# Kernel tuning notes

Hardware: AMD Instinct MI355X
Metric: run time of the kernel (lower is better)

The kernel has to match this reference:

```python
"""One inference step of a chunk-causal streaming encoder layer stack (DEPTH layers).

Each layer: macaron half-step SwiGLU FFN -> parallel head groups (differential attention
group A + forgetting attention group B) behind ONE combined input projection and ONE output
projection -> macaron half-step SwiGLU FFN -> final RMSNorm. 16 learned meta tokens are
prepended to new streams (group i) and dropped from y_prompt.

Inputs
  x_prompt      (BATCH, SEQ, D_MODEL)          first SEQ frames of BATCH new streams
  x_sample      (DEC_BATCH, DEC_SEQ, D_MODEL)  next frames of DEC_BATCH running streams
  cache_a_k     (DEPTH, DEC_BATCH, PAST_LEN, A_HEADS, 2, HEAD_DIM)  diff-attn keys (k1,k2), normed + rotary
  cache_a_v     (DEPTH, DEC_BATCH, PAST_LEN, A_HEADS, 2*HEAD_DIM)   diff-attn values
  cache_b_k     (DEPTH, DEC_BATCH, PAST_LEN, B_HEADS, HEAD_DIM)     forgetting-attn keys (normed)
  cache_b_v     (DEPTH, DEC_BATCH, PAST_LEN, B_HEADS, HEAD_DIM)     forgetting-attn values
  cache_b_logf  (DEPTH, DEC_BATCH, PAST_LEN, B_HEADS)               per-row log forget values
  meta_tokens   (N_META, D_MODEL) and per-layer weights stacked on a leading DEPTH axis.

Output tuple
  (y_prompt (BATCH, SEQ, D_MODEL),
   y_sample (DEC_BATCH, DEC_SEQ, D_MODEL),
   new_a_k_prompt (DEPTH, BATCH, N_META+SEQ, A_HEADS, 2, HEAD_DIM),
   new_a_v_prompt (DEPTH, BATCH, N_META+SEQ, A_HEADS, 2*HEAD_DIM),
   new_b_k_prompt (DEPTH, BATCH, N_META+SEQ, B_HEADS, HEAD_DIM),
   new_b_v_prompt (DEPTH, BATCH, N_META+SEQ, B_HEADS, HEAD_DIM),
   new_b_logf_prompt (DEPTH, BATCH, N_META+SEQ, B_HEADS),
   new_a_k_sample (DEPTH, DEC_BATCH, DEC_SEQ, A_HEADS, 2, HEAD_DIM),
   new_a_v_sample (DEPTH, DEC_BATCH, DEC_SEQ, A_HEADS, 2*HEAD_DIM),
   new_b_k_sample (DEPTH, DEC_BATCH, DEC_SEQ, B_HEADS, HEAD_DIM),
   new_b_v_sample (DEPTH, DEC_BATCH, DEC_SEQ, B_HEADS, HEAD_DIM),
   new_b_logf_sample (DEPTH, DEC_BATCH, DEC_SEQ, B_HEADS))
"""
import math, functools
import jax, jax.numpy as jnp
from jax import lax

D_MODEL = 2048
BATCH = 4
SEQ = 8192
DEPTH = 1
DEC_BATCH = 32
DEC_SEQ = 64
PAST_LEN = 2048

CHUNK = 64
N_META = 16
Q_BLOCK = 128
HEAD_DIM = 128
A_HEADS = 4
A_VDIM = 2 * HEAD_DIM
B_HEADS = 8
ROPE_DIM = HEAD_DIM // 4
ROPE_THETA = 500000.0
D_FF = 5632
EPS = 1e-6
FORGET_BIAS = 2.0
NEG = -1e30
A_Q = A_HEADS * 2 * HEAD_DIM
A_V = A_HEADS * A_VDIM
B_QK = B_HEADS * HEAD_DIM
N_IN = 2 * A_Q + A_V + 3 * B_QK + B_HEADS
SPLITS = (A_Q, 2 * A_Q, 2 * A_Q + A_V, 2 * A_Q + A_V + B_QK,
          2 * A_Q + A_V + 2 * B_QK, 2 * A_Q + A_V + 3 * B_QK)


def _rmsnorm(x, g):
    xf = x.astype(jnp.float32)
    y = xf * lax.rsqrt(jnp.mean(xf * xf, axis=-1, keepdims=True) + EPS)
    return (y * g.astype(jnp.float32)).astype(x.dtype)


def _swiglu(h, w1, w3, w2):
    return (jax.nn.silu(h @ w1) * (h @ w3)) @ w2


def _rope(x, pos):
    half = ROPE_DIM // 2
    inv = jnp.power(ROPE_THETA, -jnp.arange(half, dtype=jnp.float32) * 2.0 / ROPE_DIM)
    ang = pos.astype(jnp.float32)[:, None] * inv[None, :]
    shape = (1, ang.shape[0]) + (1,) * (x.ndim - 3) + (half,)
    cos = jnp.cos(ang).reshape(shape)
    sin = jnp.sin(ang).reshape(shape)
    xr = x[..., :ROPE_DIM].astype(jnp.float32)
    x1, x2 = xr[..., :half], xr[..., half:]
    rot = jnp.concatenate([x1 * cos - x2 * sin, x2 * cos + x1 * sin], axis=-1)
    return jnp.concatenate([rot.astype(x.dtype), x[..., ROPE_DIM:]], axis=-1)


def _chunk_id(r):
    return jnp.where(r < N_META, -1, (r - N_META) // CHUNK)


def _project(h, pos, w_in, b_f, g_qa, g_ka, g_qb, g_kb):
    bsz, t = h.shape[:2]
    qa, ka, va, qb, kb, vb, fb = jnp.split(h @ w_in, SPLITS, axis=-1)
    qa = _rope(_rmsnorm(qa.reshape(bsz, t, A_HEADS, 2, HEAD_DIM), g_qa), pos)
    ka = _rope(_rmsnorm(ka.reshape(bsz, t, A_HEADS, 2, HEAD_DIM), g_ka), pos)
    va = va.reshape(bsz, t, A_HEADS, A_VDIM)
    qb = _rmsnorm(qb.reshape(bsz, t, B_HEADS, HEAD_DIM), g_qb)
    kb = _rmsnorm(kb.reshape(bsz, t, B_HEADS, HEAD_DIM), g_kb)
    vb = vb.reshape(bsz, t, B_HEADS, HEAD_DIM)
    logf = jax.nn.log_sigmoid((fb + b_f).astype(jnp.float32))
    return qa, ka, va, qb, kb, vb, logf


def _diff_attn(qa, ka, va, mask, lam):
    s = jnp.einsum('bqhmd,bkhmd->bhmqk', qa, ka).astype(jnp.float32) * (HEAD_DIM ** -0.5)
    p = jax.nn.softmax(jnp.where(mask, s, NEG), axis=-1)
    p = p[:, :, 0] - lam * p[:, :, 1]
    return jnp.einsum('bhqk,bkhe->bqhe', p.astype(va.dtype), va)


def _fox_attn(qb, kb, vb, cq, ck, mask):
    s = jnp.einsum('bqhd,bkhd->bhqk', qb, kb).astype(jnp.float32) * (HEAD_DIM ** -0.5)
    s = s + (jnp.transpose(cq, (0, 2, 1))[..., :, None] - jnp.transpose(ck, (0, 2, 1))[..., None, :])
    p = jax.nn.softmax(jnp.where(mask, s, NEG), axis=-1)
    return jnp.einsum('bhqk,bkhe->bqhe', p.astype(vb.dtype), vb)


def _mix_prompt(h, lam, w_in, b_f, g_qa, g_ka, g_qb, g_kb):
    bsz, L = h.shape[:2]
    qa, ka, va, qb, kb, vb, logf = _project(h, jnp.arange(L), w_in, b_f, g_qa, g_ka, g_qb, g_kb)
    c = jnp.cumsum(logf, axis=1)
    n_blk = -(-L // Q_BLOCK)
    Lp = n_blk * Q_BLOCK

    def to_blocks(a):
        a = jnp.pad(a, [(0, 0), (0, Lp - L)] + [(0, 0)] * (a.ndim - 2))
        return jnp.moveaxis(a.reshape((bsz, n_blk, Q_BLOCK) + a.shape[2:]), 1, 0)

    krow = jnp.arange(L)
    kchunk = _chunk_id(krow)

    def block(args):
        qa_b, qb_b, cq_b, start = args
        qrow = start + jnp.arange(Q_BLOCK)
        mask_a = kchunk[None, :] <= _chunk_id(qrow)[:, None]
        mask_b = krow[None, :] <= qrow[:, None]
        return (_diff_attn(qa_b, ka, va, mask_a, lam),
                _fox_attn(qb_b, kb, vb, cq_b, c, mask_b))

    starts = jnp.arange(n_blk) * Q_BLOCK
    oa, ob = lax.map(block, (to_blocks(qa), to_blocks(qb), to_blocks(c), starts))

    def from_blocks(o):
        return jnp.moveaxis(o, 0, 1).reshape((bsz, Lp) + o.shape[3:])[:, :L]

    return from_blocks(oa), from_blocks(ob), (ka, va, kb, vb, logf)


def _mix_sample(h, ck_a, cv_a, ck_b, cv_b, clogf, lam, w_in, b_f, g_qa, g_ka, g_qb, g_kb):
    bsz, t = h.shape[:2]
    past = ck_a.shape[1]
    pos = past + jnp.arange(t)
    qa, ka, va, qb, kb, vb, logf = _project(h, pos, w_in, b_f, g_qa, g_ka, g_qb, g_kb)
    ka_all = jnp.concatenate([ck_a.astype(ka.dtype), ka], axis=1)
    va_all = jnp.concatenate([cv_a.astype(va.dtype), va], axis=1)
    kb_all = jnp.concatenate([ck_b.astype(kb.dtype), kb], axis=1)
    vb_all = jnp.concatenate([cv_b.astype(vb.dtype), vb], axis=1)
    c = jnp.cumsum(jnp.concatenate([clogf.astype(jnp.float32), logf], axis=1), axis=1)
    mask_a = jnp.ones((t, past + t), dtype=bool)
    mask_b = jnp.arange(past + t)[None, :] <= pos[:, None]
    oa = _diff_attn(qa, ka_all, va_all, mask_a, lam)
    ob = _fox_attn(qb, kb_all, vb_all, c[:, past:], c, mask_b)
    return oa, ob, (ka, va, kb, vb, logf)


def _merge(oa, ob, g_oa, g_ob, w_out, lam_init):
    bsz, t = oa.shape[:2]
    oa = _rmsnorm(oa, g_oa) * (1.0 - lam_init)
    ob = _rmsnorm(ob, g_ob)
    return jnp.concatenate([oa.reshape(bsz, t, A_V), ob.reshape(bsz, t, B_QK)], axis=-1) @ w_out


def _layer(x, mixer, lam_init, g_ffn1, f1w1, f1w3, f1w2, g_mix, g_oa, g_ob, w_out,
           g_ffn2, f2w1, f2w3, f2w2, g_final):
    x = x + 0.5 * _swiglu(_rmsnorm(x, g_ffn1), f1w1, f1w3, f1w2)
    oa, ob, new = mixer(_rmsnorm(x, g_mix))
    x = x + _merge(oa, ob, g_oa, g_ob, w_out, lam_init)
    x = x + 0.5 * _swiglu(_rmsnorm(x, g_ffn2), f2w1, f2w3, f2w2)
    return _rmsnorm(x, g_final), new


def setup_inputs(seed: int = 0) -> dict:
    key = jax.random.key(seed)
    ks = iter(jax.random.split(key, 48))

    def nrm(shape, scale):
        return scale * jax.random.normal(next(ks), shape, jnp.float32)

    def gain(shape):
        return 1.0 + nrm(shape, 0.05)

    d = D_MODEL
    return {
        'x_prompt': nrm((BATCH, SEQ, d), 1.0),
        'x_sample': nrm((DEC_BATCH, DEC_SEQ, d), 1.0),
        'cache_a_k': nrm((DEPTH, DEC_BATCH, PAST_LEN, A_HEADS, 2, HEAD_DIM), 1.0),
        'cache_a_v': nrm((DEPTH, DEC_BATCH, PAST_LEN, A_HEADS, A_VDIM), 1.0),
        'cache_b_k': nrm((DEPTH, DEC_BATCH, PAST_LEN, B_HEADS, HEAD_DIM), 1.0),
        'cache_b_v': nrm((DEPTH, DEC_BATCH, PAST_LEN, B_HEADS, HEAD_DIM), 1.0),
        'cache_b_logf': jax.nn.log_sigmoid(FORGET_BIAS + nrm((DEPTH, DEC_BATCH, PAST_LEN, B_HEADS), 1.0)),
        'meta_tokens': nrm((N_META, d), 1.0),
        'g_ffn1': gain((DEPTH, d)),
        'ffn1_w1': nrm((DEPTH, d, D_FF), d ** -0.5),
        'ffn1_w3': nrm((DEPTH, d, D_FF), d ** -0.5),
        'ffn1_w2': nrm((DEPTH, D_FF, d), D_FF ** -0.5),
        'g_mix': gain((DEPTH, d)),
        'w_in': nrm((DEPTH, d, N_IN), d ** -0.5),
        'b_f': FORGET_BIAS + nrm((DEPTH, B_HEADS), 0.1),
        'g_qa': gain((DEPTH, HEAD_DIM)),
        'g_ka': gain((DEPTH, HEAD_DIM)),
        'g_qb': gain((DEPTH, HEAD_DIM)),
        'g_kb': gain((DEPTH, HEAD_DIM)),
        'lambda_q1': nrm((DEPTH, HEAD_DIM), 0.1),
        'lambda_k1': nrm((DEPTH, HEAD_DIM), 0.1),
        'lambda_q2': nrm((DEPTH, HEAD_DIM), 0.1),
        'lambda_k2': nrm((DEPTH, HEAD_DIM), 0.1),
        'g_oa': gain((DEPTH, A_VDIM)),
        'g_ob': gain((DEPTH, HEAD_DIM)),
        'w_out': nrm((DEPTH, A_V + B_QK, d), (A_V + B_QK) ** -0.5),
        'g_ffn2': gain((DEPTH, d)),
        'ffn2_w1': nrm((DEPTH, d, D_FF), d ** -0.5),
        'ffn2_w3': nrm((DEPTH, d, D_FF), d ** -0.5),
        'ffn2_w2': nrm((DEPTH, D_FF, d), D_FF ** -0.5),
        'g_final': gain((DEPTH, d)),
    }


def reference(x_prompt, x_sample, cache_a_k, cache_a_v, cache_b_k, cache_b_v, cache_b_logf,
              meta_tokens, g_ffn1, ffn1_w1, ffn1_w3, ffn1_w2, g_mix, w_in, b_f,
              g_qa, g_ka, g_qb, g_kb, lambda_q1, lambda_k1, lambda_q2, lambda_k2,
              g_oa, g_ob, w_out, g_ffn2, ffn2_w1, ffn2_w3, ffn2_w2, g_final):
    bsz = x_prompt.shape[0]
    meta = jnp.broadcast_to(meta_tokens.astype(x_prompt.dtype)[None], (bsz, N_META, x_prompt.shape[2]))
    xp = jnp.concatenate([meta, x_prompt], axis=1)
    xs = x_sample
    new_p = [[] for _ in range(5)]
    new_s = [[] for _ in range(5)]
    for l in range(DEPTH):
        lam_init = 0.8 - 0.6 * math.exp(-0.3 * l)
        lam = (jnp.exp(jnp.sum(lambda_q1[l].astype(jnp.float32) * lambda_k1[l].astype(jnp.float32)))
               - jnp.exp(jnp.sum(lambda_q2[l].astype(jnp.float32) * lambda_k2[l].astype(jnp.float32)))
               + lam_init)
        proj_w = (w_in[l], b_f[l], g_qa[l], g_ka[l], g_qb[l], g_kb[l])
        rest = (lam_init, g_ffn1[l], ffn1_w1[l], ffn1_w3[l], ffn1_w2[l], g_mix[l], g_oa[l], g_ob[l],
                w_out[l], g_ffn2[l], ffn2_w1[l], ffn2_w3[l], ffn2_w2[l], g_final[l])
        mix_p = functools.partial(_mix_prompt, lam=lam, w_in=proj_w[0], b_f=proj_w[1], g_qa=proj_w[2],
                                  g_ka=proj_w[3], g_qb=proj_w[4], g_kb=proj_w[5])
        mix_s = functools.partial(_mix_sample, ck_a=cache_a_k[l], cv_a=cache_a_v[l], ck_b=cache_b_k[l],
                                  cv_b=cache_b_v[l], clogf=cache_b_logf[l], lam=lam, w_in=proj_w[0],
                                  b_f=proj_w[1], g_qa=proj_w[2], g_ka=proj_w[3], g_qb=proj_w[4],
                                  g_kb=proj_w[5])
        xp, st_p = _layer(xp, mix_p, *rest)
        xs, st_s = _layer(xs, mix_s, *rest)
        for i in range(5):
            new_p[i].append(st_p[i])
            new_s[i].append(st_s[i])
    y_prompt = xp[:, N_META:]
    y_sample = xs
    return (y_prompt, y_sample,
            jnp.stack(new_p[0]), jnp.stack(new_p[1]), jnp.stack(new_p[2]), jnp.stack(new_p[3]), jnp.stack(new_p[4]),
            jnp.stack(new_s[0]), jnp.stack(new_s[1]), jnp.stack(new_s[2]), jnp.stack(new_s[3]), jnp.stack(new_s[4]))
```

## Files before the change

### kernel.hip

```cpp
#include <hip/hip_runtime.h>
#include <cstdio>
#include <cstdint>

#ifndef MK_PER_PHASE
#define MK_PER_PHASE 0
#endif

namespace pg8 {
#define PG8_LAS __attribute__((address_space(3)))
typedef unsigned short bf16_t;
typedef short bf16x8 __attribute__((ext_vector_type(8)));
typedef float f32x4 __attribute__((ext_vector_type(4)));
typedef unsigned u32x4 __attribute__((ext_vector_type(4)));
constexpr int BM = 256, BK = 64, HALF = 128, HTB = HALF * BK * 2  , STAGE_BYTES = 8 * HTB, NXCD = 8, WGM = 8;

__host__ __device__ __forceinline__ int lds_byte(int r, int c) { const int st = (r >> 4) * 2 + (c >> 5), rr = r & 15, cc = c & 31, ob = rr * 64 + cc * 2; return st * 1024 + (ob ^ (((ob >> 9) & 1) << 5)); }
__host__ __device__ __forceinline__ void stage_rc(int b, int& R, int& C) { const int st = b / 1024, sb = b % 1024, swz = sb ^ (((sb >> 9) & 1) << 5); R = (st >> 1) * 16 + swz / 64; C = (st & 1) * 32 + (swz % 64) / 2; }
__host__ __device__ __forceinline__ int perm32(int rho) { const int n = rho >> 4, i = rho & 15; return 8 * (i >> 2) + 4 * n + (i & 3); }

struct Unit { int pm, pn, ko, si; };
struct Gemm { const bf16_t* A; const bf16_t* Bt; int M, N, K, ld; };

struct StaticOrder {
    int nM, nN, nwg, G, c, nr;
    __host__ __device__ __forceinline__ void init(int M, int N, int G_, int c_) { nM = M / BM; nN = N / BM; nwg = nM * nN; G = G_; c = c_; nr = 1 << 30; }
    __host__ __device__ __forceinline__ void decode(int wgid, Unit& u) const {
        { const int q = nwg / NXCD, r = nwg % NXCD, xcd = wgid % NXCD, off = wgid / NXCD; wgid = (xcd < r ? xcd * (q + 1) : r * (q + 1) + (xcd - r) * q) + off; }
        const int nig = WGM * nN, gid = wgid / nig, fm = gid * WGM, gsz = (nM - fm) < WGM ? (nM - fm) : WGM;
        u.pm = fm + ((wgid % nig) % gsz); u.pn = (wgid % nig) / gsz; u.ko = 0; u.si = 0;
    }
    __host__ __device__ __forceinline__ bool next(int i, Unit& u) const {
        const long L = (long)i * G + c; if (L >= nwg || i >= nr) return false;
        decode((int)L, u); return true;
    }
    __device__ __forceinline__ void a_ready(const Unit&) const {}
    __device__ __forceinline__ void done(const Unit&) const {}
};
struct TailOrder {
    StaticOrder S; int base, nitems, split, kpart;
    __host__ __device__ __forceinline__ void init(int M, int N, int G_, int c_, int split_, int kpart_) { S.init(M, N, G_, c_); base = (S.nwg / G_) * G_; split = split_; kpart = kpart_; nitems = (S.nwg - base) * split_; }
    __host__ __device__ __forceinline__ bool next(int i, Unit& u) const {
        const int I = i * S.G + S.c; if (I >= nitems) return false;
        S.decode(base + I / split, u); u.ko = (I % split) * kpart; u.si = I; return true;
    }
    __device__ __forceinline__ void a_ready(const Unit&) const {}
    __device__ __forceinline__ void done(const Unit&) const {}
};
__device__ __forceinline__ unsigned cvt_pk_bf16(float lo, float hi) { unsigned r; asm volatile("v_cvt_pk_bf16_f32 %0, %1, %2" : "=v"(r) : "v"(lo), "v"(hi)); return r; }
typedef unsigned u32x2 __attribute__((ext_vector_type(2)));

constexpr int R_SMP = 32768, R_META = 34816, R_END = 34832;
constexpr int SEQP_ = 8208, PSTR_ = 8256, SSTR_ = 2112, SROW_S0_ = 4 * 8256;

struct EpiSwiGLU {
    static constexpr bool PERM = true, AFTER_DRAIN = false;
    bf16_t* H; int ldh;
    __device__ __forceinline__ void operator()(const f32x4 (&acc)[2][2][4][2], const Unit& u, int wr, int wc, int fr, int fq) const {
        const int row0 = u.pm * BM + wr * 64 + fr, col0 = u.pn * HALF + wc * 32 + 8 * fq;
#pragma unroll
        for (int ai = 0; ai < 2; ++ai)
#pragma unroll
            for (int m = 0; m < 4; ++m) {
                bf16_t* rowp = H + (size_t)(row0 + ai * HALF + m * 16) * ldh + col0;
                float h[8];
#pragma unroll
                for (int n = 0; n < 2; ++n)
#pragma unroll
                    for (int i = 0; i < 4; ++i) { const float g = acc[ai][0][m][n][i], up = acc[ai][1][m][n][i];
                        const float e = __builtin_amdgcn_exp2f(-1.4426950408889634f * g);
                        h[n * 4 + i] = g * __builtin_amdgcn_rcpf(1.0f + e) * up; }
                u32x4 w; w.x = cvt_pk_bf16(h[0], h[1]); w.y = cvt_pk_bf16(h[2], h[3]); w.z = cvt_pk_bf16(h[4], h[5]); w.w = cvt_pk_bf16(h[6], h[7]);
                *(u32x4*)rowp = w;
            }
    }
};

template <int MODE> struct EpiResid {
    static constexpr bool PERM = false, AFTER_DRAIN = false;
    float* out; const float* xp; const float* xs; const float* meta; float alpha;
    __device__ __forceinline__ void operator()(const f32x4 (&acc)[2][2][4][2], const Unit& u, int wr, int wc, int fr, int fq) const {
        const int row0 = u.pm * BM + wr * 64 + fr, col0 = u.pn * BM + wc * 32 + 4 * fq;
#pragma unroll
        for (int ai = 0; ai < 2; ++ai) {
            f32x4 b[4][2][2];
#pragma unroll
            for (int m = 0; m < 4; ++m) {
                const int R = row0 + ai * HALF + m * 16;
                const float* bp;
                if (MODE == 0) bp = out + (size_t)R * 2048 + col0;
                else bp = (R < R_SMP) ? xp + (size_t)R * 2048 + col0 : (R < R_META) ? xs + (size_t)(R - R_SMP) * 2048 + col0 : (R < R_END) ? meta + (size_t)(R - R_META) * 2048 + col0 : nullptr;
#pragma unroll
                for (int bj = 0; bj < 2; ++bj)
#pragma unroll
                    for (int n = 0; n < 2; ++n) { b[m][bj][n] = (f32x4){0.f, 0.f, 0.f, 0.f}; if (MODE == 0 || bp) b[m][bj][n] = *(const f32x4*)(bp + bj * HALF + n * 16); }
            }
            __builtin_amdgcn_sched_barrier(0);
#pragma unroll
            for (int m = 0; m < 4; ++m) {
                float* op = out + (size_t)(row0 + ai * HALF + m * 16) * 2048 + col0;
#pragma unroll
                for (int bj = 0; bj < 2; ++bj)
#pragma unroll
                    for (int n = 0; n < 2; ++n) *(f32x4*)(op + bj * HALF + n * 16) = b[m][bj][n] + acc[ai][bj][m][n] * alpha;
            }
            __builtin_amdgcn_sched_barrier(0);
        }
    }
};

struct EpiSlab {
    static constexpr bool PERM = false, AFTER_DRAIN = false;
    float* slabs;
    __device__ __forceinline__ void operator()(const f32x4 (&acc)[2][2][4][2], const Unit& u, int wr, int wc, int fr, int fq) const {
        float* sb = slabs + (size_t)u.si * 65536 + (size_t)(wr * 64 + fr) * 256 + wc * 32 + 4 * fq;
#pragma unroll
        for (int ai = 0; ai < 2; ++ai)
#pragma unroll
            for (int m = 0; m < 4; ++m)
#pragma unroll
                for (int bj = 0; bj < 2; ++bj)
#pragma unroll
                    for (int n = 0; n < 2; ++n) *(f32x4*)(sb + (size_t)(ai * HALF + m * 16) * 256 + bj * HALF + n * 16) = acc[ai][bj][m][n];
    }
};

struct EpiQKV {
    static constexpr bool PERM = false, AFTER_DRAIN = false;
    float* out; bf16_t* QA; bf16_t* KA; const PG8_LAS float* gains; PG8_LAS float* P;
    size_t q_stride, s_stride, o_p0, o_pstride, o_s0, o_sstride;
    __device__ __forceinline__ void operator()(const f32x4 (&acc)[2][2][4][2], const Unit& u, int wr, int wc, int fr, int fq) const {
        const int grp = u.pn >> 2, tcol = (u.pn & 3) * 256;
        const bool normed = (grp != 2 && grp != 5), roped = grp < 2, isq = (grp == 0 || grp == 3);
        if (normed) {
#pragma unroll
            for (int ai = 0; ai < 2; ++ai)
#pragma unroll
                for (int m = 0; m < 4; ++m)
#pragma unroll
                    for (int bj = 0; bj < 2; ++bj) {
                        const f32x4 a = acc[ai][bj][m][0], b = acc[ai][bj][m][1];
                        float s = (a[0] * a[0] + a[1] * a[1]) + (a[2] * a[2] + a[3] * a[3]) + (b[0] * b[0] + b[1] * b[1]) + (b[2] * b[2] + b[3] * b[3]);
                        s += __shfl_xor(s, 16); s += __shfl_xor(s, 32);
                        if (fq == 0) P[((ai * HALF + wr * 64 + m * 16 + fr) * 2 + bj) * 4 + wc] = s;
                    }
            asm volatile("s_waitcnt lgkmcnt(0)" ::: "memory"); __builtin_amdgcn_s_barrier(); asm volatile("" ::: "memory");
        }
        f32x4 g[2];
        {
            const PG8_LAS float* gv = gains + (grp < 2 ? grp : grp - 1) * 128;
            const float qs = isq ? 0.08838834764831845f * 1.4426950408889634f : 1.0f;
#pragma unroll
            for (int n = 0; n < 2; ++n) g[n] = normed ? *(const PG8_LAS f32x4*)(gv + wc * 32 + n * 16 + 4 * fq) * qs : (f32x4){1.f, 1.f, 1.f, 1.f};
        }
        const int sidx_ = grp - 1 - (grp > 3 ? 1 : 0);
        bf16_t* sbuf = KA + (size_t)(sidx_ < 0 ? 0 : sidx_) * s_stride;
        bf16_t* qbuf = QA + (grp == 3 ? q_stride : 0);
        const size_t o_p = o_p0 + (size_t)(sidx_ < 0 ? 0 : sidx_) * o_pstride;
        const size_t o_s = o_s0 + (size_t)(sidx_ < 0 ? 0 : sidx_) * o_sstride;
        const int colw = tcol + wc * 32 + 4 * fq;
        float rinv[4];
#pragma unroll
        for (int i = 0; i < 4; ++i) rinv[i] = __builtin_amdgcn_exp2f(-(float)(4 * fq + i) * (18.931568569324174f / 16.0f)) * 0.15915494309189535f;
#pragma unroll
        for (int ai = 0; ai < 2; ++ai)
#pragma unroll
            for (int m = 0; m < 4; ++m) {
                const int R = u.pm * BM + ai * HALF + wr * 64 + m * 16 + fr;
                float rstd2[2] = {1.f, 1.f};
                if (normed) {
#pragma unroll
                    for (int bj = 0; bj < 2; ++bj) { const f32x4 q = *(const PG8_LAS f32x4*)(P + ((ai * HALF + wr * 64 + m * 16 + fr) * 2 + bj) * 4);
                        rstd2[bj] = __builtin_amdgcn_rsqf(((q[0] + q[1]) + (q[2] + q[3])) * (1.0f / 128.0f) + 1e-6f); }
                }
                if (R < R_END) {
                f32x4 cs = (f32x4){1.f, 1.f, 1.f, 1.f}, sn = (f32x4){0.f, 0.f, 0.f, 0.f};
                if (roped && wc == 0) {
                    const int pos = (R < R_SMP) ? 16 + (R & 8191) : (R < R_META) ? 2048 + (R & 63) : (R - R_META);
                    const float fp = (float)pos;
#pragma unroll
                    for (int i = 0; i < 4; ++i) { float rev = fp * rinv[i]; rev = __builtin_amdgcn_fractf(rev); cs[i] = __builtin_amdgcn_cosf(rev); sn[i] = __builtin_amdgcn_sinf(rev); }
                }
#pragma unroll
                for (int bj = 0; bj < 2; ++bj) {
                    f32x4 v0 = acc[ai][bj][m][0] * rstd2[bj] * g[0], v1 = acc[ai][bj][m][1] * rstd2[bj] * g[1];
                    if (roped && wc == 0) { const f32x4 x1 = v0, x2 = v1; v0 = x1 * cs - x2 * sn; v1 = x2 * cs + x1 * sn; }
                    const int col = colw + bj * HALF;
                    u32x2 w0, w1; w0.x = cvt_pk_bf16(v0[0], v0[1]); w0.y = cvt_pk_bf16(v0[2], v0[3]); w1.x = cvt_pk_bf16(v1[0], v1[1]); w1.y = cvt_pk_bf16(v1[2], v1[3]);
                    if (isq) {
                        if (R < R_META) { bf16_t* q = qbuf + (size_t)R * 1024 + col; *(u32x2*)q = w0; *(u32x2*)(q + 16) = w1; }
                    } else if (R < R_SMP) {
                        const int b = R >> 13, t = R & 8191;
                        float* o = out + o_p + ((size_t)(b * SEQP_ + 16 + t) * 1024 + col); *(f32x4*)o = v0; *(f32x4*)(o + 16) = v1;
                        bf16_t* s = sbuf + ((size_t)(b * PSTR_ + 64 + t) * 1024 + col); *(u32x2*)s = w0; *(u32x2*)(s + 16) = w1;
                    } else if (R < R_META) {
                        const int sidx = (R - R_SMP) >> 6, i = R & 63;
                        float* o = out + o_s + ((size_t)(R - R_SMP) * 1024 + col); *(f32x4*)o = v0; *(f32x4*)(o + 16) = v1;
                        bf16_t* s = sbuf + ((size_t)(SROW_S0_ + sidx * SSTR_ + 2048 + i) * 1024 + col); *(u32x2*)s = w0; *(u32x2*)(s + 16) = w1;
                    } else {
                        const int mi = R - R_META;
#pragma unroll
                        for (int b = 0; b < 4; ++b) {
                            float* o = out + o_p + ((size_t)(b * SEQP_ + mi) * 1024 + col); *(f32x4*)o = v0; *(f32x4*)(o + 16) = v1;
                            bf16_t* s = sbuf + ((size_t)(b * PSTR_ + mi) * 1024 + col); *(u32x2*)s = w0; *(u32x2*)(s + 16) = w1;
                        }
                    }
                }
                }
                __builtin_amdgcn_sched_barrier(0);
            }
    }
};

template <class Epi, class Sched, bool ALIGN_EPI = false, bool SP2 = false>
__device__ __forceinline__ void gemm_phase(PG8_LAS unsigned char* lds, const Gemm g, const Sched& S, const Epi& E) {
    const int tid = threadIdx.x, wid = __builtin_amdgcn_readfirstlane(tid >> 6), lane = tid & 63, wr = wid >> 2, wc = wid & 3, fr = lane & 15, fq = lane >> 4;
    const int K = g.ld, nt = g.K / BK;
    unsigned voffA[2], voffB[2];
#pragma unroll
    for (int i = 0; i < 2; ++i) { int R, C; stage_rc(tid * 16 + i * 8192, R, C); const int Rb = Epi::PERM ? ((R & ~31) + perm32(R & 31)) : R;
        voffA[i] = (unsigned)(R * K + C) * 2u; voffB[i] = (unsigned)(Rb * K + C) * 2u; }
    const size_t kstep = (size_t)(BK * 2);
    const size_t hstep = (size_t)HALF * K * 2;
    const size_t tstep = 2 * hstep;
    const unsigned ldsw = (unsigned)wid * 1024u;
    const int aoff = lds_byte(wr * 64 + fr, fq * 8), boff = lds_byte(wc * 32 + fr, fq * 8);
#define PG8_SA(b, h) (((b) * 2 + (h)) * HTB)
#define PG8_SB(b, h) ((4 + (b) * 2 + (h)) * HTB)
#define PG8_STAGE(bufoff, gbase, voff) do { _Pragma("unroll") for (int _i = 0; _i < 2; ++_i) \
        __builtin_amdgcn_global_load_lds((const unsigned*)((const char*)(gbase) + (voff)[_i]), (PG8_LAS unsigned*)(lds + (bufoff) + ldsw + _i * 8192), 16, 0, 0); } while (0)
#define PG8_LDA(dst, b, h) do { _Pragma("unroll") for (int m = 0; m < 4; ++m) _Pragma("unroll") for (int k = 0; k < 2; ++k) dst[m][k] = *(const PG8_LAS bf16x8*)(lds + PG8_SA(b, h) + aoff + m * 2048 + k * 1024); } while (0)
#define PG8_LDB(dst, b, h) do { _Pragma("unroll") for (int n = 0; n < 2; ++n) _Pragma("unroll") for (int k = 0; k < 2; ++k) dst[n][k] = *(const PG8_LAS bf16x8*)(lds + PG8_SB(b, h) + boff + n * 2048 + k * 1024); } while (0)
#define PG8_MMA(ai, bj, At, Bt) do { __builtin_amdgcn_s_setprio(1); _Pragma("unroll") for (int m = 0; m < 4; ++m) _Pragma("unroll") for (int n = 0; n < 2; ++n) _Pragma("unroll") for (int k = 0; k < 2; ++k) \
        acc[ai][bj][m][n] = __builtin_amdgcn_mfma_f32_16x16x32_bf16(Bt[n][k], At[m][k], acc[ai][bj][m][n], 0, 0, 0); __builtin_amdgcn_s_setprio(0); } while (0)
#define PG8_WAIT_V(n) asm volatile("s_waitcnt vmcnt(" #n ")" ::: "memory")
#define PG8_WAIT_L(n) asm volatile("s_waitcnt lgkmcnt(" #n ")" ::: "memory")
#define PG8_BAR __builtin_amdgcn_s_barrier()
#define PG8_SCHED __builtin_amdgcn_sched_barrier(0)
    Unit cur, nxt; int ui = 0;
    if (!S.next(0, cur)) return;
    f32x4 acc[2][2][4][2];
#pragma unroll
    for (int a = 0; a < 2; ++a)
#pragma unroll
        for (int b = 0; b < 2; ++b)
#pragma unroll
            for (int m = 0; m < 4; ++m)
#pragma unroll
                for (int n = 0; n < 2; ++n) acc[a][b][m][n] = (f32x4){0.f, 0.f, 0.f, 0.f};
    bf16x8 At[4][2], B0[2][2], B1[2][2];
    const char* cA = (const char*)g.A + (size_t)cur.pm * tstep + (size_t)cur.ko * 2; const char* cB = (const char*)g.Bt + (size_t)cur.pn * tstep + (size_t)cur.ko * 2;
    S.a_ready(cur);
    if constexpr (SP2) {
        PG8_STAGE(PG8_SB(0, 0), cB, voffB); PG8_STAGE(PG8_SB(0, 1), cB + hstep, voffB); PG8_STAGE(PG8_SA(0, 0), cA, voffA); PG8_STAGE(PG8_SA(0, 1), cA + hstep, voffA);
        if (wr == 1) PG8_BAR;
        PG8_WAIT_V(2); PG8_BAR;
        PG8_STAGE(PG8_SB(1, 0), cB + kstep, voffB); PG8_STAGE(PG8_SA(1, 0), cA + kstep, voffA); PG8_STAGE(PG8_SB(1, 1), cB + hstep + kstep, voffB);
        PG8_WAIT_V(6); PG8_BAR;
    } else {
        PG8_STAGE(PG8_SB(0, 0), cB, voffB); PG8_STAGE(PG8_SA(0, 0), cA, voffA); PG8_STAGE(PG8_SB(0, 1), cB + hstep, voffB); PG8_STAGE(PG8_SA(0, 1), cA + hstep, voffA);
        if (wr == 1) PG8_BAR;
        PG8_WAIT_V(4); PG8_BAR;
        PG8_STAGE(PG8_SB(1, 0), cB + kstep, voffB); PG8_STAGE(PG8_SA(1, 0), cA + kstep, voffA); PG8_STAGE(PG8_SB(1, 1), cB + hstep + kstep, voffB);
        PG8_WAIT_V(6); PG8_BAR;
    }
    for (;;) {
        const bool has_next = S.next(ui + 1, nxt);
        const char* nA = has_next ? (const char*)g.A + (size_t)nxt.pm * tstep + (size_t)nxt.ko * 2 : cA; const char* nB = has_next ? (const char*)g.Bt + (size_t)nxt.pn * tstep + (size_t)nxt.ko * 2 : cB;
        for (int t = 0; t < nt; t += 2) {
            const bool last = (t == nt - 2);
            const char* a1 = cA + (size_t)(t + 1) * kstep;
            const char* a2 = last ? nA : cA + (size_t)(t + 2) * kstep; const char* b2 = last ? nB : cB + (size_t)(t + 2) * kstep;
            const char* a3 = a2 + kstep; const char* b3 = b2 + kstep;
            if (last && has_next) S.a_ready(nxt);
            if constexpr (SP2) {
            PG8_LDB(B0, 0, 0); PG8_LDB(B1, 0, 1); PG8_SCHED; PG8_LDA(At, 0, 0); PG8_STAGE(PG8_SA(1, 1), a1 + hstep, voffA);
            PG8_WAIT_V(8); PG8_WAIT_L(0); PG8_BAR; PG8_MMA(0, 0, At, B0); PG8_MMA(0, 1, At, B1); PG8_BAR; PG8_SCHED;
            PG8_LDA(At, 0, 1); PG8_STAGE(PG8_SB(0, 0), b2, voffB); PG8_STAGE(PG8_SB(0, 1), b2 + hstep, voffB); PG8_STAGE(PG8_SA(0, 0), a2, voffA);
            PG8_WAIT_V(8); PG8_WAIT_L(0); PG8_BAR; PG8_MMA(1, 0, At, B0); PG8_MMA(1, 1, At, B1); PG8_BAR; PG8_SCHED;
            PG8_LDB(B0, 1, 0); PG8_LDB(B1, 1, 1); PG8_SCHED; PG8_LDA(At, 1, 0); PG8_STAGE(PG8_SA(0, 1), a2 + hstep, voffA);
            PG8_WAIT_V(8); PG8_WAIT_L(0); PG8_BAR; PG8_MMA(0, 0, At, B0); PG8_MMA(0, 1, At, B1); PG8_BAR; PG8_SCHED;
            PG8_LDA(At, 1, 1); PG8_STAGE(PG8_SB(1, 0), b3, voffB); PG8_STAGE(PG8_SB(1, 1), b3 + hstep, voffB); PG8_STAGE(PG8_SA(1, 0), a3, voffA);
            PG8_WAIT_V(8); PG8_WAIT_L(0); PG8_BAR; PG8_MMA(1, 0, At, B0); PG8_MMA(1, 1, At, B1); PG8_BAR; PG8_SCHED;
            } else {
            PG8_LDB(B0, 0, 0); PG8_SCHED; PG8_LDA(At, 0, 0); PG8_STAGE(PG8_SA(1, 1), a1 + hstep, voffA);
            PG8_WAIT_L(8); PG8_BAR; PG8_WAIT_L(0); PG8_MMA(0, 0, At, B0); PG8_BAR; PG8_SCHED;
            PG8_LDB(B1, 0, 1); PG8_STAGE(PG8_SB(0, 0), b2, voffB);
            PG8_BAR; PG8_WAIT_L(0); PG8_MMA(0, 1, At, B1); PG8_BAR;
            PG8_LDA(At, 0, 1); PG8_STAGE(PG8_SA(0, 0), a2, voffA);
            PG8_BAR; PG8_WAIT_L(0); PG8_MMA(1, 0, At, B0); PG8_BAR; PG8_SCHED;
            PG8_STAGE(PG8_SB(0, 1), b2 + hstep, voffB);
            PG8_WAIT_V(6); PG8_BAR; PG8_MMA(1, 1, At, B1); PG8_BAR;
            PG8_LDB(B0, 1, 0); PG8_SCHED; PG8_LDA(At, 1, 0); PG8_STAGE(PG8_SA(0, 1), a2 + hstep, voffA);
            PG8_WAIT_L(8); PG8_BAR; PG8_WAIT_L(0); PG8_MMA(0, 0, At, B0); PG8_BAR; PG8_SCHED;
            PG8_LDB(B1, 1, 1); PG8_STAGE(PG8_SB(1, 0), b3, voffB);
            PG8_BAR; PG8_WAIT_L(0); PG8_MMA(0, 1, At, B1); PG8_BAR;
            PG8_LDA(At, 1, 1); PG8_STAGE(PG8_SA(1, 0), a3, voffA);
            PG8_BAR; PG8_WAIT_L(0); PG8_MMA(1, 0, At, B0); PG8_BAR; PG8_SCHED;
            PG8_STAGE(PG8_SB(1, 1), b3 + hstep, voffB);
            PG8_WAIT_V(6); PG8_BAR; PG8_MMA(1, 1, At, B1); PG8_BAR;
            }
        }
        if constexpr (ALIGN_EPI) { if (wr == 0) PG8_BAR; }
        if constexpr (!Epi::AFTER_DRAIN) { E(acc, cur, wr, wc, fr, fq); S.done(cur); }
        if (!has_next) break;
#pragma unroll
        for (int a = 0; a < 2; ++a)
#pragma unroll
            for (int b = 0; b < 2; ++b)
#pragma unroll
                for (int m = 0; m < 4; ++m)
#pragma unroll
                    for (int n = 0; n < 2; ++n) acc[a][b][m][n] = (f32x4){0.f, 0.f, 0.f, 0.f};
        cur = nxt; cA = nA; cB = nB; ++ui;
        if constexpr (ALIGN_EPI) { if (wr == 1) PG8_BAR; }
    }
    PG8_WAIT_V(0);
    if constexpr (!ALIGN_EPI) { if (wr == 0) PG8_BAR; }
    PG8_BAR;
    if constexpr (Epi::AFTER_DRAIN) { E.fused(acc, cur, wr, wc, fr, fq, lds, wid, lane); S.done(cur); }
#undef PG8_SA
#undef PG8_SB
#undef PG8_STAGE
#undef PG8_LDA
#undef PG8_LDB
#undef PG8_MMA
#undef PG8_WAIT_V
#undef PG8_WAIT_L
#undef PG8_BAR
#undef PG8_SCHED
}
}
namespace att {
#define ALAS __attribute__((address_space(3)))
typedef unsigned short bf16;
typedef short bf16x8 __attribute__((ext_vector_type(8)));
typedef short s16x4 __attribute__((ext_vector_type(4)));
typedef float f32x16 __attribute__((ext_vector_type(16)));
typedef float f32x4 __attribute__((ext_vector_type(4)));
typedef unsigned u32x4 __attribute__((ext_vector_type(4)));
#define KSWZ(row, colB) ((row) * 256 + ((colB) ^ (((row) & 7) << 4)))
#define ASBAR() __builtin_amdgcn_sched_barrier(0)
__device__ __forceinline__ int crow(int r, int hi) { return (r & 3) + 8 * (r >> 2) + 4 * hi; }
__device__ __forceinline__ unsigned cvtpk(float lo, float hi) { unsigned r; asm volatile("v_cvt_pk_bf16_f32 %0, %1, %2" : "=v"(r) : "v"(lo), "v"(hi)); return r; }
__device__ __forceinline__ int v_rd_base(int lane) { return ((lane & 3) << 3) | (((lane >> 2) & 3) << 6) | (((lane >> 4) & 1) << 5) | (((lane >> 5) & 1) << 8); }
constexpr int v_rd_off(int d0, int ks, int half) { return d0 * 512 + ks * 4096 + half * 2048; }
template <int OFF> __device__ __forceinline__ s16x4 tr_read(int vb) { s16x4 r; asm volatile("ds_read_b64_tr_b16 %0, %1 offset:%2" : "=&v"(r) : "v"(vb), "i"(OFF) : "memory"); return r; }
template <int D0> __device__ __forceinline__ void pv_one(f32x16& od, int vb, bf16x8 pa0, bf16x8 pa1, bf16x8 pa2, bf16x8 pa3) {
    const s16x4 l0 = tr_read<v_rd_off(D0, 0, 0)>(vb), h0 = tr_read<v_rd_off(D0, 0, 1)>(vb), l1 = tr_read<v_rd_off(D0, 1, 0)>(vb), h1 = tr_read<v_rd_off(D0, 1, 1)>(vb);
    const s16x4 l2 = tr_read<v_rd_off(D0, 2, 0)>(vb), h2 = tr_read<v_rd_off(D0, 2, 1)>(vb), l3 = tr_read<v_rd_off(D0, 3, 0)>(vb), h3 = tr_read<v_rd_off(D0, 3, 1)>(vb);
    asm volatile("s_waitcnt lgkmcnt(0)" ::: "memory"); ASBAR();
#define APK(L, H) (bf16x8){L[0], L[1], L[2], L[3], H[0], H[1], H[2], H[3]}
    od = __builtin_amdgcn_mfma_f32_32x32x16_bf16(pa0, APK(l0, h0), od, 0, 0, 0);
    od = __builtin_amdgcn_mfma_f32_32x32x16_bf16(pa1, APK(l1, h1), od, 0, 0, 0);
    od = __builtin_amdgcn_mfma_f32_32x32x16_bf16(pa2, APK(l2, h2), od, 0, 0, 0);
    od = __builtin_amdgcn_mfma_f32_32x32x16_bf16(pa3, APK(l3, h3), od, 0, 0, 0);
#undef APK
}

template <int OFF> __device__ __forceinline__ bf16x8 lds_rd128(int addr) { bf16x8 r; asm volatile("ds_read_b128 %0, %1 offset:%2" : "=&v"(r) : "v"(addr), "i"(OFF) : "memory"); return r; }
template <int D0> struct QkChain {
    static __device__ __forceinline__ void run(f32x16& p0, f32x16& p1, const bf16x8 (&qr)[8], const int (&ka)[4], bf16x8 ca, bf16x8 cb) {
        bf16x8 na, nb;
        if constexpr (D0 < 7) { na = lds_rd128<((D0 + 1) >> 2) * 128>(ka[(D0 + 1) & 3]); nb = lds_rd128<((D0 + 1) >> 2) * 128 + 8192>(ka[(D0 + 1) & 3]); asm volatile("s_waitcnt lgkmcnt(2)" ::: "memory"); }
        else { asm volatile("s_waitcnt lgkmcnt(0)" ::: "memory"); }
        ASBAR();
        p0 = __builtin_amdgcn_mfma_f32_32x32x16_bf16(ca, qr[D0], p0, 0, 0, 0);
        p1 = __builtin_amdgcn_mfma_f32_32x32x16_bf16(cb, qr[D0], p1, 0, 0, 0);
        ASBAR();
        if constexpr (D0 < 7) QkChain<D0 + 1>::run(p0, p1, qr, ka, na, nb);
    }
};
template <int B> __device__ __forceinline__ void tr8(s16x4 (&f)[8], int vb) {
    constexpr int base = (B >> 2) * 16384, D0 = B & 3;
    f[0] = tr_read<base + v_rd_off(D0, 0, 0)>(vb); f[1] = tr_read<base + v_rd_off(D0, 0, 1)>(vb); f[2] = tr_read<base + v_rd_off(D0, 1, 0)>(vb); f[3] = tr_read<base + v_rd_off(D0, 1, 1)>(vb);
    f[4] = tr_read<base + v_rd_off(D0, 2, 0)>(vb); f[5] = tr_read<base + v_rd_off(D0, 2, 1)>(vb); f[6] = tr_read<base + v_rd_off(D0, 3, 0)>(vb); f[7] = tr_read<base + v_rd_off(D0, 3, 1)>(vb);
}
__device__ __forceinline__ void pv4(f32x16& od, const s16x4 (&f)[8], bf16x8 pa0, bf16x8 pa1, bf16x8 pa2, bf16x8 pa3) {
#define APK(L, H) (bf16x8){L[0], L[1], L[2], L[3], H[0], H[1], H[2], H[3]}
    od = __builtin_amdgcn_mfma_f32_32x32x16_bf16(pa0, APK(f[0], f[1]), od, 0, 0, 0);
    od = __builtin_amdgcn_mfma_f32_32x32x16_bf16(pa1, APK(f[2], f[3]), od, 0, 0, 0);
    od = __builtin_amdgcn_mfma_f32_32x32x16_bf16(pa2, APK(f[4], f[5]), od, 0, 0, 0);
    od = __builtin_amdgcn_mfma_f32_32x32x16_bf16(pa3, APK(f[6], f[7]), od, 0, 0, 0);
#undef APK
}
template <int NB, int B = 0> struct PvChain {
    static __device__ __forceinline__ void run(f32x16* o, int vb, s16x4 (&cur)[8], bf16x8 pa0, bf16x8 pa1, bf16x8 pa2, bf16x8 pa3) {
        s16x4 nxt[8];
        if constexpr (B + 1 < NB) { tr8<B + 1>(nxt, vb); asm volatile("s_waitcnt lgkmcnt(8)" ::: "memory"); }
        else { asm volatile("s_waitcnt lgkmcnt(0)" ::: "memory"); }
        ASBAR();
        pv4(o[B], cur, pa0, pa1, pa2, pa3);
        ASBAR();
        if constexpr (B + 1 < NB) PvChain<NB, B + 1>::run(o, vb, nxt, pa0, pa1, pa2, pa3);
    }
};
template <int NB> __device__ __forceinline__ void pv_all(f32x16* o, int vb, bf16x8 pa0, bf16x8 pa1, bf16x8 pa2, bf16x8 pa3) {
    s16x4 f0[8]; tr8<0>(f0, vb);
    PvChain<NB, 0>::run(o, vb, f0, pa0, pa1, pa2, pa3);
}

constexpr int A_RING = 131072;
constexpr int A_WS = 131072 + 256;
constexpr int A_CK = A_WS + 2048;
constexpr int A_QW = 131072 + 16;
constexpr float THR2 = 11.5f;

template <int PPR, int NPT> __device__ __forceinline__ void conv_tile(const float* __restrict__ ck, const float* __restrict__ cv, bf16* __restrict__ dk, bf16* __restrict__ dv, int tile, int ct, int nct) {
    constexpr int NP = 64 * PPR;
    f32x4 x[2 * NPT];
#pragma unroll
    for (int u = 0; u < NPT; ++u) { const int p = ct + u * nct;
        if (p < 2 * NP) { const int q = p % NP; const float* src = ((p < NP) ? ck : cv) + (size_t)(64 * tile + q / PPR) * 1024 + (q % PPR) * 8; x[2 * u] = *(const f32x4*)src; x[2 * u + 1] = *(const f32x4*)(src + 4); } }
#pragma unroll
    for (int u = 0; u < NPT; ++u) { const int p = ct + u * nct;
        if (p < 2 * NP) { const int q = p % NP; bf16* dst = ((p < NP) ? dk : dv) + (size_t)(64 * tile + q / PPR) * 1024 + (q % PPR) * 8;
            u32x4 w = {cvtpk(x[2 * u][0], x[2 * u][1]), cvtpk(x[2 * u][2], x[2 * u][3]), cvtpk(x[2 * u + 1][0], x[2 * u + 1][1]), cvtpk(x[2 * u + 1][2], x[2 * u + 1][3])};
            *(u32x4*)dst = w; } }
}

struct UnitP {
    int kind;
    int h;
    long orow0;
    long srow0;
    int ntiles;
    int qb;
};

template <int DV, bool FOX>
__device__ __forceinline__ void attn_unit(ALAS unsigned char* lds, const UnitP U, const bf16* __restrict__ Qg, const bf16* __restrict__ Kg, const bf16* __restrict__ Vg,
                                          const float* __restrict__ cT, const float* __restrict__ gout, float lam, float prune_thr, bf16* __restrict__ merged,
                                          const float* __restrict__ cacheK, const float* __restrict__ cacheV, int wid, int lane) {
    constexpr int NS = DV / 128;
    constexpr int STAGE = 2 * NS * 16384;
    asm volatile("" : "+v"(lane));
    const int r32 = lane & 31, hi = lane >> 5;
    const bool sample = U.kind >= 2;
    const int rg = (DV == 256) ? (wid & 3) : wid, map = (DV == 256) ? (wid >> 2) : 0;
    const bool active = sample ? (rg < 2) : true;
    int wlast, jd, dq0; const int lim0 = sample ? 63 : 15;
    if (DV == 256) { wlast = sample ? 32 : (2 * U.qb + 1 + (rg >> 1)); jd = -1; dq0 = 0; }
    else { jd = sample ? 32 : (1 + 4 * U.qb + (wid >> 1)); wlast = jd; dq0 = sample ? 32 * wid : 32 * (wid & 1); }
    const int qcol = (DV == 256) ? (U.h * 256 + map * 128) : U.h * 128;
    const int kcol = (DV == 256) ? U.h * 256 : U.h * 128, vcol = kcol;
    unsigned kofs[2], vofs[2];
#pragma unroll
    for (int i = 0; i < 2; ++i) {
        const int pi = 64 * (wid + 8 * i) + lane;
        const int row = pi >> 4, ch = (pi & 15) ^ (row & 7); kofs[i] = (unsigned)(row * 1024 + ch * 8) * 2u;
        const int sub = pi >> 5, rem = pi & 31, kk = (sub >> 2) * 8 + (rem >> 2), c = (sub & 3) * 32 + (rem & 3) * 8;
        const int k = (kk & ~0xC) | ((kk & 4) << 1) | ((kk & 8) >> 1); vofs[i] = (unsigned)(k * 1024 + c) * 2u;
    }
    const float* ck = nullptr; const float* cv = nullptr; bf16* dk = nullptr; bf16* dv = nullptr;
    if (sample) {
        const int sidx = (int)((U.srow0 - 33024) / 2112);
        ck = cacheK + (size_t)sidx * 2048 * 1024 + kcol; cv = cacheV + (size_t)sidx * 2048 * 1024 + vcol;
        dk = (bf16*)Kg + (size_t)U.srow0 * 1024 + kcol; dv = (bf16*)Vg + (size_t)U.srow0 * 1024 + vcol;
        const int tid = wid * 64 + lane;
        conv_tile<16 * NS, (2 * 64 * 16 * NS + 511) / 512>(ck, cv, dk, dv, 0, tid, 512);
        conv_tile<16 * NS, (2 * 64 * 16 * NS + 511) / 512>(ck, cv, dk, dv, 1, tid, 512);
        asm volatile("s_waitcnt vmcnt(0)" ::: "memory"); __builtin_amdgcn_s_barrier();
        __builtin_amdgcn_fence(__ATOMIC_ACQUIRE, "agent"); asm volatile("s_waitcnt vmcnt(0)" ::: "memory");
    }
    const char* kbase = (const char*)Kg + ((size_t)U.srow0 * 1024 + kcol) * 2;
    const char* vbase = (const char*)Vg + ((size_t)U.srow0 * 1024 + vcol) * 2;
    const float* cth = FOX ? cT + (size_t)U.h * 100608 + U.srow0 : nullptr;
#define A_ISSUE(j, s) do { const size_t _to = (size_t)(j) * (64 * 1024 * 2); \
        _Pragma("unroll") for (int _ks = 0; _ks < NS; ++_ks) _Pragma("unroll") for (int _i = 0; _i < 2; ++_i) \
            __builtin_amdgcn_global_load_lds((const unsigned*)(kbase + _to + _ks * 256 + kofs[_i]), (ALAS unsigned*)(lds + (s) * STAGE + _ks * 16384 + (wid + 8 * _i) * 1024), 16, 0, 0); \
        _Pragma("unroll") for (int _vs = 0; _vs < NS; ++_vs) _Pragma("unroll") for (int _i = 0; _i < 2; ++_i) \
            __builtin_amdgcn_global_load_lds((const unsigned*)(vbase + _to + _vs * 256 + vofs[_i]), (ALAS unsigned*)(lds + (s) * STAGE + (NS + _vs) * 16384 + (wid + 8 * _i) * 1024), 16, 0, 0); \
        if (FOX && wid == 0) __builtin_amdgcn_global_load_lds((const unsigned*)(cth + (j) * 64 + lane), (ALAS unsigned*)(lds + A_CK + (s) * 256), 4, 0, 0); } while (0)
    if (sample && !active) {
        constexpr int NCONV = (DV == 256) ? 4 : 6;
        const int cw = (DV == 256) ? ((wid >> 2) * 2 + (wid & 3) - 2) : (wid - 2), ct = cw * 64 + lane;
        A_ISSUE(0, 0);
        for (int j = 0; j < U.ntiles; ++j) {
            const int s = j & 1;
            asm volatile("s_waitcnt vmcnt(0)" ::: "memory"); __builtin_amdgcn_s_barrier(); asm volatile("" ::: "memory");
            if (j + 1 < U.ntiles) A_ISSUE(j + 1, s ^ 1);
            if (j + 2 < 32) conv_tile<16 * NS, (2 * 64 * 16 * NS + 64 * NCONV - 1) / (64 * NCONV)>(ck, cv, dk, dv, j + 2, ct, 64 * NCONV);
        }
        asm volatile("s_waitcnt vmcnt(0) lgkmcnt(0)" ::: "memory");
        __builtin_amdgcn_s_barrier();
        if constexpr (DV == 256) { __builtin_amdgcn_s_barrier(); __builtin_amdgcn_s_barrier(); }
        return;
    }
    bf16x8 qr[8];
    if (active) {
        const bf16* Qw = Qg + (size_t)(U.orow0 + rg * 32 + r32) * 1024 + qcol + hi * 8;
#pragma unroll
        for (int d0 = 0; d0 < 8; ++d0) qr[d0] = *(const bf16x8*)(Qw + d0 * 16);
    } else {
#pragma unroll
        for (int d0 = 0; d0 < 8; ++d0) qr[d0] = (bf16x8){0, 0, 0, 0, 0, 0, 0, 0};
    }
    float m_reg = -1e30f, l_reg = 0.f;
    f32x16 o[DV / 32];
#pragma unroll
    for (int d = 0; d < DV / 32; ++d) o[d] = (f32x16){};
    ALAS float* ws = (ALAS float*)(lds + A_WS) + wid * 64;
    const int vb0 = (int)(unsigned)(uintptr_t)(lds + NS * 16384) + v_rd_base(lane);
    int kx[4];
#pragma unroll
    for (int d = 0; d < 4; ++d) kx[d] = r32 * 256 + ((d * 32 + hi * 16) ^ ((r32 & 7) << 4));

    int j0 = 0;
    if (FOX && !sample) {
        const float ci0 = cth[64 + 256 * U.qb];
        int first = U.ntiles - 1;
        for (int base = 1; base < U.ntiles; base += 64) {
            const int jj = base + lane; bool ok = false;
            if (jj < U.ntiles) ok = (ci0 - cth[64 * jj + 63]) + prune_thr >= 0.f;
            const unsigned long long bm = __ballot(ok);
            if (bm) { first = base + (int)__builtin_ctzll(bm); break; }
        }
        first = __builtin_amdgcn_readfirstlane(first);
        j0 = (first <= 1) ? 0 : first;
    }
    if (wid < 4) __builtin_amdgcn_s_setprio(2);
    A_ISSUE(j0, j0 & 1);
    for (int j = j0; j < U.ntiles; ++j) {
        const int s = j & 1;
        asm volatile("s_waitcnt vmcnt(0)" ::: "memory"); __builtin_amdgcn_s_barrier(); asm volatile("" ::: "memory");
        if (j + 1 < U.ntiles) A_ISSUE(j + 1, s ^ 1);
        if (active && j <= wlast) {
            const ALAS char* Ks = (const ALAS char*)(lds + s * STAGE + map * 16384);
            f32x16 p0 = (f32x16){}, p1 = (f32x16){};
            {
                int ka[4];
#pragma unroll
                for (int i = 0; i < 4; ++i) ka[i] = (int)(unsigned)(uintptr_t)Ks + kx[i];
                bf16x8 k0a = lds_rd128<0>(ka[0]), k0b = lds_rd128<8192>(ka[0]);
                QkChain<0>::run(p0, p1, qr, ka, k0a, k0b);
            }
            if (FOX) {
                const ALAS float* ckp = (const ALAS float*)(lds + A_CK + s * 256) + 4 * hi;
#pragma unroll
                for (int g = 0; g < 4; ++g) {
                    const f32x4 c0 = *(const ALAS f32x4*)(ckp + 8 * g), c1 = *(const ALAS f32x4*)(ckp + 32 + 8 * g);
#pragma unroll
                    for (int i = 0; i < 4; ++i) { p0[4 * g + i] -= c0[i]; p1[4 * g + i] -= c1[i]; }
                }
            }
            if ((j == 0 && lim0 < 63) || j == jd) {
                int lim = 63; if (j == 0) lim = lim0; if (j == jd) { const int l2 = dq0 + r32; lim = l2 < lim ? l2 : lim; }
                const int limh = lim - 4 * hi;
                const float NEG = -__builtin_inff();
#pragma unroll
                for (int r = 0; r < 16; ++r) { const int cr = (r & 3) + 8 * (r >> 2); if (cr > limh) p0[r] = NEG; if (cr + 32 > limh) p1[r] = NEG; }
            }
            float pmax = p0[0];
#pragma unroll
            for (int r = 1; r < 16; ++r) pmax = fmaxf(pmax, p0[r]);
#pragma unroll
            for (int r = 0; r < 16; ++r) pmax = fmaxf(pmax, p1[r]);
            { auto rr = __builtin_amdgcn_permlane32_swap(__float_as_uint(pmax), __float_as_uint(pmax), false, false); pmax = fmaxf(__uint_as_float(rr[0]), __uint_as_float(rr[1])); }
            float mn, alpha;
            if (__all(pmax - m_reg <= THR2)) { mn = m_reg; alpha = 1.f; }
            else { mn = fmaxf(m_reg, pmax); alpha = __builtin_amdgcn_exp2f(m_reg - mn); m_reg = mn; }
#pragma unroll
            for (int r = 0; r < 16; ++r) { p0[r] = __builtin_amdgcn_exp2f(p0[r] - mn); p1[r] = __builtin_amdgcn_exp2f(p1[r] - mn); }
            if (__any(alpha < 1.f)) {
                if (hi == 0) ws[r32] = alpha;
                asm volatile("s_waitcnt lgkmcnt(0)" ::: "memory");
#pragma unroll
                for (int r = 0; r < 16; ++r) { const float a = ws[crow(r, hi)];
#pragma unroll
                    for (int d = 0; d < DV / 32; ++d) o[d][r] *= a; }
            }
            float ps = 0.f;
#pragma unroll
            for (int r = 0; r < 16; ++r) ps += p0[r] + p1[r];
            { auto rr = __builtin_amdgcn_permlane32_swap(__float_as_uint(ps), __float_as_uint(ps), false, false); ps = __uint_as_float(rr[0]) + __uint_as_float(rr[1]); }
            l_reg = l_reg * alpha + ps;
            bf16x8 pa0, pa1, pa2, pa3;
#define PK4(P, B_, OUT) do { unsigned a0 = cvtpk(P[B_ + 0], P[B_ + 1]), a1 = cvtpk(P[B_ + 2], P[B_ + 3]); unsigned b0_ = cvtpk(P[B_ + 4], P[B_ + 5]), b1_ = cvtpk(P[B_ + 6], P[B_ + 7]); \
        auto r0 = __builtin_amdgcn_permlane32_swap(a0, b0_, false, false); auto r1 = __builtin_amdgcn_permlane32_swap(a1, b1_, false, false); \
        u32x4 w = {r0[0], r1[0], r0[1], r1[1]}; OUT = *reinterpret_cast<bf16x8*>(&w); } while (0)
            PK4(p0, 0, pa0); PK4(p0, 8, pa1); PK4(p1, 0, pa2); PK4(p1, 8, pa3);
#undef PK4
            const int vb = vb0 + s * STAGE;
            pv_all<DV / 32>(o, vb, pa0, pa1, pa2, pa3);
        }
    }
#undef A_ISSUE
    __builtin_amdgcn_s_setprio(0);
    float rli[16];
    if (active) {
        if (hi == 0) ws[r32] = l_reg;
        asm volatile("s_waitcnt lgkmcnt(0)" ::: "memory");
#pragma unroll
        for (int r = 0; r < 16; ++r) rli[r] = __builtin_amdgcn_rcpf(ws[crow(r, hi)]);
    }
    asm volatile("s_waitcnt lgkmcnt(0)" ::: "memory"); __builtin_amdgcn_s_barrier(); asm volatile("" ::: "memory");
    if constexpr (DV == 256) {
        ALAS float* X = (ALAS float*)lds + (size_t)rg * (32 * 256);
        if (active && map == 1) {
            int xw = (4 * hi) * 256 + r32; asm volatile("" : "+v"(xw));
#pragma unroll
            for (int r = 0; r < 16; ++r)
#pragma unroll
                for (int d = 0; d < 8; ++d) X[xw + ((r & 3) + 8 * (r >> 2)) * 256 + d * 32] = o[d][r] * rli[r];
        }
        asm volatile("s_waitcnt lgkmcnt(0)" ::: "memory"); __builtin_amdgcn_s_barrier(); asm volatile("" ::: "memory");
        if (active && map == 0) {
            float ss[16];
            int xo = (4 * hi) * 256 + r32; asm volatile("" : "+v"(xo));
#pragma unroll
            for (int r = 0; r < 16; ++r) { float a = 0.f;
#pragma unroll
                for (int d = 0; d < 8; ++d) { const float v = o[d][r] * rli[r] - lam * X[xo + ((r & 3) + 8 * (r >> 2)) * 256 + d * 32]; o[d][r] = v; a += v * v; }
                ss[r] = a; }
#pragma unroll
            for (int r = 0; r < 16; ++r) { float a = ss[r]; a += __shfl_xor(a, 1); a += __shfl_xor(a, 2); a += __shfl_xor(a, 4); a += __shfl_xor(a, 8); a += __shfl_xor(a, 16);
                ss[r] = __builtin_amdgcn_rsqf(a * (1.0f / 256.0f) + 1e-6f) * 0.8f; }
            float gv[8];
            int go = r32; asm volatile("" : "+v"(go));
#pragma unroll
            for (int d = 0; d < 8; ++d) gv[d] = gout[go + d * 32];
            bf16* ob = merged + (size_t)(U.orow0 + rg * 32) * 2048 + U.h * 256;
            int oo = (4 * hi) * 2048 + r32; asm volatile("" : "+v"(oo));
#pragma unroll
            for (int r = 0; r < 16; ++r) { bf16* op = ob + (oo + ((r & 3) + 8 * (r >> 2)) * 2048);
#pragma unroll
                for (int d = 0; d < 8; ++d) op[d * 32] = (bf16)(cvtpk(o[d][r] * ss[r] * gv[d], 0.f) & 0xffffu); }
        }
        asm volatile("s_waitcnt lgkmcnt(0)" ::: "memory"); __builtin_amdgcn_s_barrier(); asm volatile("" ::: "memory");
    } else {
        if (active) {
            float ss[16];
#pragma unroll
            for (int r = 0; r < 16; ++r) { float a = 0.f;
#pragma unroll
                for (int d = 0; d < 4; ++d) { const float v = o[d][r] * rli[r]; o[d][r] = v; a += v * v; }
                ss[r] = a; }
#pragma unroll
            for (int r = 0; r < 16; ++r) { float a = ss[r]; a += __shfl_xor(a, 1); a += __shfl_xor(a, 2); a += __shfl_xor(a, 4); a += __shfl_xor(a, 8); a += __shfl_xor(a, 16);
                ss[r] = __builtin_amdgcn_rsqf(a * (1.0f / 128.0f) + 1e-6f); }
            float gv[4];
            int go = r32; asm volatile("" : "+v"(go));
#pragma unroll
            for (int d = 0; d < 4; ++d) gv[d] = gout[go + d * 32];
            bf16* ob = merged + (size_t)(U.orow0 + rg * 32) * 2048 + 1024 + U.h * 128;
            int oo = (4 * hi) * 2048 + r32; asm volatile("" : "+v"(oo));
#pragma unroll
            for (int r = 0; r < 16; ++r) { bf16* op = ob + (oo + ((r & 3) + 8 * (r >> 2)) * 2048);
#pragma unroll
                for (int d = 0; d < 4; ++d) op[d * 32] = (bf16)(cvtpk(o[d][r] * ss[r] * gv[d], 0.f) & 0xffffu); }
        }
    }
}


typedef float f32x4a __attribute__((ext_vector_type(4)));
__device__ __forceinline__ float xr16_max(float v) { auto r = __builtin_amdgcn_permlane16_swap(__float_as_uint(v), __float_as_uint(v), false, false); v = fmaxf(__uint_as_float(r[0]), __uint_as_float(r[1]));
    auto q = __builtin_amdgcn_permlane32_swap(__float_as_uint(v), __float_as_uint(v), false, false); return fmaxf(__uint_as_float(q[0]), __uint_as_float(q[1])); }
__device__ __forceinline__ float xr16_sum(float v) { auto r = __builtin_amdgcn_permlane16_swap(__float_as_uint(v), __float_as_uint(v), false, false); v = __uint_as_float(r[0]) + __uint_as_float(r[1]);
    auto q = __builtin_amdgcn_permlane32_swap(__float_as_uint(v), __float_as_uint(v), false, false); return __uint_as_float(q[0]) + __uint_as_float(q[1]); }
template <int I> struct Qk16 {
    static __device__ __forceinline__ void run(f32x4a (&sc)[2][4], const bf16x8 (&qf)[2][4], const int (&ka)[4], bf16x8 cur) {
        bf16x8 nxt;
        if constexpr (I < 15) { nxt = lds_rd128<((I + 1) & 3) * 4096>(ka[(I + 1) >> 2]); asm volatile("s_waitcnt lgkmcnt(1)" ::: "memory"); }
        else { asm volatile("s_waitcnt lgkmcnt(0)" ::: "memory"); }
        ASBAR();
        constexpr int ks = I >> 2, t = I & 3;
        sc[0][t] = __builtin_amdgcn_mfma_f32_16x16x32_bf16(cur, qf[0][ks], sc[0][t], 0, 0, 0);
        sc[1][t] = __builtin_amdgcn_mfma_f32_16x16x32_bf16(cur, qf[1][ks], sc[1][t], 0, 0, 0);
        ASBAR();
        if constexpr (I < 15) Qk16<I + 1>::run(sc, qf, ka, nxt);
    }
};
template <int DT> __device__ __forceinline__ void tr4(s16x4 (&f)[4], int vb) {
    constexpr int b = (DT >> 3) * 16384 + ((DT & 7) >> 1) * 512;
    f[0] = tr_read<b>(vb); f[1] = tr_read<b + 4096>(vb); f[2] = tr_read<b + 8192>(vb); f[3] = tr_read<b + 8192 + 4096>(vb);
}
template <int DT> struct Pv16 {
    static __device__ __forceinline__ void run(f32x4a (&o)[2][16], int ve, int vo, s16x4 (&cur)[4], const bf16x8 (&pb)[2][2]) {
        s16x4 nxt[4];
        if constexpr (DT < 15) { tr4<DT + 1>(nxt, ((DT + 1) & 1) ? vo : ve); asm volatile("s_waitcnt lgkmcnt(4)" ::: "memory"); }
        else { asm volatile("s_waitcnt lgkmcnt(0)" ::: "memory"); }
        ASBAR();
        const bf16x8 va0 = (bf16x8){cur[0][0], cur[0][1], cur[0][2], cur[0][3], cur[1][0], cur[1][1], cur[1][2], cur[1][3]};
        const bf16x8 va1 = (bf16x8){cur[2][0], cur[2][1], cur[2][2], cur[2][3], cur[3][0], cur[3][1], cur[3][2], cur[3][3]};
        o[0][DT] = __builtin_amdgcn_mfma_f32_16x16x32_bf16(va0, pb[0][0], o[0][DT], 0, 0, 0);
        o[1][DT] = __builtin_amdgcn_mfma_f32_16x16x32_bf16(va0, pb[1][0], o[1][DT], 0, 0, 0);
        o[0][DT] = __builtin_amdgcn_mfma_f32_16x16x32_bf16(va1, pb[0][1], o[0][DT], 0, 0, 0);
        o[1][DT] = __builtin_amdgcn_mfma_f32_16x16x32_bf16(va1, pb[1][1], o[1][DT], 0, 0, 0);
        ASBAR();
        if constexpr (DT < 15) Pv16<DT + 1>::run(o, ve, vo, nxt, pb);
    }
};

__device__ __forceinline__ void attn_unit_a16(ALAS unsigned char* lds, const UnitP U, const bf16* __restrict__ Qg, const bf16* __restrict__ Kg, const bf16* __restrict__ Vg,
                                              const float* __restrict__ gout, float lam, bf16* __restrict__ merged, const float* __restrict__ cacheK, const float* __restrict__ cacheV, int wid, int lane) {
    constexpr int NS = 2, STAGE = 65536;
    asm volatile("" : "+v"(lane));
    const int c = lane & 15, g = lane >> 4;
    const bool sample = U.kind >= 2;
    const int rg = wid & 3, map = wid >> 2;
    const bool active = sample ? (rg < 2) : true;
    const int wlast = sample ? 32 : (2 * U.qb + 1 + (rg >> 1)); const int lim0 = sample ? 63 : 15;
    const int qcol = U.h * 256 + map * 128, kcol = U.h * 256, vcol = kcol;
    unsigned kofs[2], vofs[2];
#pragma unroll
    for (int i = 0; i < 2; ++i) {
        const int pi = 64 * (wid + 8 * i) + lane;
        const int row = pi >> 4, ch = (pi & 15) ^ (row & 15); kofs[i] = (unsigned)(row * 1024 + ch * 8) * 2u;
        const int sub = pi >> 5, rem = pi & 31, kk = (sub >> 2) * 8 + (rem >> 2), cc = (sub & 3) * 32 + ((rem & 3) ^ (((sub >> 2) & 1) << 1)) * 8;
        const int k = (kk & ~0xC) | ((kk & 4) << 1) | ((kk & 8) >> 1); vofs[i] = (unsigned)(k * 1024 + cc) * 2u;
    }
    const float* ck = nullptr; const float* cv = nullptr; bf16* dk = nullptr; bf16* dv = nullptr;
    if (sample) {
        const int sidx = (int)((U.srow0 - 33024) / 2112);
        ck = cacheK + (size_t)sidx * 2048 * 1024 + kcol; cv = cacheV + (size_t)sidx * 2048 * 1024 + vcol;
        dk = (bf16*)Kg + (size_t)U.srow0 * 1024 + kcol; dv = (bf16*)Vg + (size_t)U.srow0 * 1024 + vcol;
        asm volatile("" : "+s"(ck), "+s"(cv), "+s"(dk), "+s"(dv));
        const int tid = wid * 64 + lane;
        conv_tile<32, 8>(ck, cv, dk, dv, 0, tid, 512);
        conv_tile<32, 8>(ck, cv, dk, dv, 1, tid, 512);
        asm volatile("s_waitcnt vmcnt(0)" ::: "memory"); __builtin_amdgcn_s_barrier();
        __builtin_amdgcn_fence(__ATOMIC_ACQUIRE, "agent"); asm volatile("s_waitcnt vmcnt(0)" ::: "memory");
    }
    const char* kbase = (const char*)Kg + ((size_t)U.srow0 * 1024 + kcol) * 2;
    const char* vbase = (const char*)Vg + ((size_t)U.srow0 * 1024 + vcol) * 2;
#define A16_ISSUE(j, s) do { const size_t _to = (size_t)(j) * (64 * 1024 * 2); \
        _Pragma("unroll") for (int _ks = 0; _ks < NS; ++_ks) _Pragma("unroll") for (int _i = 0; _i < 2; ++_i) \
            __builtin_amdgcn_global_load_lds((const unsigned*)(kbase + _to + _ks * 256 + kofs[_i]), (ALAS unsigned*)(lds + (s) * STAGE + _ks * 16384 + (wid + 8 * _i) * 1024), 16, 0, 0); \
        _Pragma("unroll") for (int _vs = 0; _vs < NS; ++_vs) _Pragma("unroll") for (int _i = 0; _i < 2; ++_i) \
            __builtin_amdgcn_global_load_lds((const unsigned*)(vbase + _to + _vs * 256 + vofs[_i]), (ALAS unsigned*)(lds + (s) * STAGE + (NS + _vs) * 16384 + (wid + 8 * _i) * 1024), 16, 0, 0); } while (0)
    if (sample && !active) {
        const int ct = ((wid >> 2) * 2 + (wid & 3) - 2) * 64 + lane;
        A16_ISSUE(0, 0);
        for (int j = 0; j < U.ntiles; ++j) {
            const int s = j & 1;
            asm volatile("s_waitcnt vmcnt(0)" ::: "memory"); __builtin_amdgcn_s_barrier(); asm volatile("" ::: "memory");
            if (j + 1 < U.ntiles) A16_ISSUE(j + 1, s ^ 1);
            asm volatile("" : "+s"(ck), "+s"(cv), "+s"(dk), "+s"(dv));
            if (j + 2 < 32) { conv_tile<32, 8>(ck, cv, dk, dv, j + 2, ct, 512); conv_tile<32, 8>(ck, cv, dk, dv, j + 2, ct + 256, 512); }
        }
        asm volatile("s_waitcnt vmcnt(0) lgkmcnt(0)" ::: "memory");
        __builtin_amdgcn_s_barrier(); __builtin_amdgcn_s_barrier(); __builtin_amdgcn_s_barrier();
        return;
    }
    bf16x8 qf[2][4];
    if (active) {
#pragma unroll
        for (int a = 0; a < 2; ++a) { const bf16* Qw = Qg + (size_t)(U.orow0 + rg * 32 + 16 * a + c) * 1024 + qcol + 8 * g;
#pragma unroll
            for (int ks = 0; ks < 4; ++ks) qf[a][ks] = *(const bf16x8*)(Qw + 32 * ks); }
    } else {
#pragma unroll
        for (int a = 0; a < 2; ++a)
#pragma unroll
            for (int ks = 0; ks < 4; ++ks) qf[a][ks] = (bf16x8){0, 0, 0, 0, 0, 0, 0, 0};
    }
    float m_reg[2] = {-1e30f, -1e30f}, l_reg[2] = {0.f, 0.f};
    f32x4a o[2][16];
#pragma unroll
    for (int a = 0; a < 2; ++a)
#pragma unroll
        for (int d = 0; d < 16; ++d) o[a][d] = (f32x4a){0.f, 0.f, 0.f, 0.f};
    int kx[4];
#pragma unroll
    for (int ks = 0; ks < 4; ++ks) kx[ks] = c * 256 + ((64 * ks + 16 * g) ^ (c << 4));
    const int vbl = (int)(unsigned)(uintptr_t)(lds + NS * 16384) + (g & 1) * 2048 + (g >> 1) * 256 + (c >> 2) * 64;
    const int vbE = vbl + (((c & 3) * 8) ^ ((g & 1) << 5)), vbO = vbl + ((32 + (c & 3) * 8) ^ ((g & 1) << 5));

    A16_ISSUE(0, 0);
    for (int j = 0; j < U.ntiles; ++j) {
        const int s = j & 1;
        asm volatile("s_waitcnt vmcnt(0)" ::: "memory"); __builtin_amdgcn_s_barrier(); asm volatile("" ::: "memory");
        if (j + 1 < U.ntiles) A16_ISSUE(j + 1, s ^ 1);
        if (active && j <= wlast) {
            f32x4a sc[2][4];
#pragma unroll
            for (int a = 0; a < 2; ++a)
#pragma unroll
                for (int t = 0; t < 4; ++t) sc[a][t] = (f32x4a){0.f, 0.f, 0.f, 0.f};
            {
                const int Ks = (int)(unsigned)(uintptr_t)(lds + s * STAGE + map * 16384);
                int ka[4];
#pragma unroll
                for (int i = 0; i < 4; ++i) ka[i] = Ks + kx[i];
                bf16x8 k0 = lds_rd128<0>(ka[0]);
                Qk16<0>::run(sc, qf, ka, k0);
            }
            if (j == 0 && lim0 < 63) {
                const float NEG = -__builtin_inff();
#pragma unroll
                for (int a = 0; a < 2; ++a)
#pragma unroll
                    for (int t = 1; t < 4; ++t) sc[a][t] = (f32x4a){NEG, NEG, NEG, NEG};
            }
            float pm[2], al[2] = {1.f, 1.f}, mn[2];
#pragma unroll
            for (int a = 0; a < 2; ++a) { float v = sc[a][0][0];
#pragma unroll
                for (int t = 0; t < 4; ++t)
#pragma unroll
                    for (int r = 0; r < 4; ++r) v = fmaxf(v, sc[a][t][r]);
                pm[a] = xr16_max(v); }
            if (__all((pm[0] - m_reg[0] <= THR2) && (pm[1] - m_reg[1] <= THR2))) { mn[0] = m_reg[0]; mn[1] = m_reg[1]; }
            else {
#pragma unroll
                for (int a = 0; a < 2; ++a) { mn[a] = fmaxf(m_reg[a], pm[a]); al[a] = __builtin_amdgcn_exp2f(m_reg[a] - mn[a]); m_reg[a] = mn[a]; }
                if (__any(al[0] < 1.f || al[1] < 1.f)) {
#pragma unroll
                    for (int a = 0; a < 2; ++a)
#pragma unroll
                        for (int d = 0; d < 16; ++d) o[a][d] = o[a][d] * al[a];
                }
            }
            bf16x8 pb[2][2];
#pragma unroll
            for (int a = 0; a < 2; ++a) { float ps = 0.f;
#pragma unroll
                for (int t = 0; t < 4; ++t)
#pragma unroll
                    for (int r = 0; r < 4; ++r) { const float e = __builtin_amdgcn_exp2f(sc[a][t][r] - mn[a]); sc[a][t][r] = e; ps += e; }
                l_reg[a] = l_reg[a] * al[a] + xr16_sum(ps);
#pragma unroll
                for (int s2 = 0; s2 < 2; ++s2) { u32x4 w = {cvtpk(sc[a][2 * s2][0], sc[a][2 * s2][1]), cvtpk(sc[a][2 * s2][2], sc[a][2 * s2][3]), cvtpk(sc[a][2 * s2 + 1][0], sc[a][2 * s2 + 1][1]), cvtpk(sc[a][2 * s2 + 1][2], sc[a][2 * s2 + 1][3])};
                    pb[a][s2] = *reinterpret_cast<bf16x8*>(&w); } }
            { const int ve = vbE + s * STAGE, vo = vbO + s * STAGE; s16x4 f0[4]; tr4<0>(f0, ve); Pv16<0>::run(o, ve, vo, f0, pb); }
        }
    }
#undef A16_ISSUE
    asm volatile("s_waitcnt lgkmcnt(0)" ::: "memory"); __builtin_amdgcn_s_barrier(); asm volatile("" ::: "memory");
    ALAS float* X = (ALAS float*)lds + (size_t)rg * (32 * 256);
    int xo = c * 256 + 4 * g; asm volatile("" : "+v"(xo));
    if (active && map == 1) {
#pragma unroll
        for (int a = 0; a < 2; ++a) { const float rl = __builtin_amdgcn_rcpf(l_reg[a]);
#pragma unroll
            for (int d = 0; d < 16; ++d) *(ALAS f32x4a*)(X + xo + a * 16 * 256 + d * 16) = o[a][d] * rl; }
    }
    asm volatile("s_waitcnt lgkmcnt(0)" ::: "memory"); __builtin_amdgcn_s_barrier(); asm volatile("" ::: "memory");
    if (active && map == 0) {
        int go = 4 * g; asm volatile("" : "+v"(go));
        bf16* ob = merged + (size_t)(U.orow0 + rg * 32) * 2048 + U.h * 256;
        int oo = c * 2048 + 4 * g; asm volatile("" : "+v"(oo));
#pragma unroll
        for (int a = 0; a < 2; ++a) { const float rl = __builtin_amdgcn_rcpf(l_reg[a]); float ss = 0.f;
#pragma unroll
            for (int d = 0; d < 16; ++d) { const f32x4a x2 = *(const ALAS f32x4a*)(X + xo + a * 16 * 256 + d * 16); const f32x4a v = o[a][d] * rl - x2 * lam; o[a][d] = v;
                ss += (v[0] * v[0] + v[1] * v[1]) + (v[2] * v[2] + v[3] * v[3]); }
            const float rs = __builtin_amdgcn_rsqf(xr16_sum(ss) * (1.0f / 256.0f) + 1e-6f) * 0.8f;
#pragma unroll
            for (int d = 0; d < 16; ++d) { const f32x4a gv = *(const f32x4a*)(gout + go + d * 16); const f32x4a v = o[a][d] * rs * gv;
                typedef unsigned u32x2a __attribute__((ext_vector_type(2)));
                u32x2a w; w.x = cvtpk(v[0], v[1]); w.y = cvtpk(v[2], v[3]);
                *(u32x2a*)(ob + oo + a * 16 * 2048 + d * 16) = w; } }
    }
    asm volatile("s_waitcnt lgkmcnt(0)" ::: "memory"); __builtin_amdgcn_s_barrier(); asm volatile("" ::: "memory");
}

constexpr int N_Q_UNITS = 94 + 16 + 16 + 32 + 18 + 128;
__device__ __forceinline__ bool decode_unit(int q, int w, UnitP& U) {
    auto Ap = [&](int L, int bh) { U.kind = 0; U.qb = L; const int b = bh >> 2; U.h = bh & 3; U.orow0 = (long)b * 8192 + 128 * L; U.srow0 = (long)b * 8256; U.ntiles = 2 * L + 3; };
    auto Bp = [&](int L, int bh) { U.kind = 1; U.qb = L; const int b = bh >> 3; U.h = bh & 7; U.orow0 = (long)b * 8192 + 256 * L; U.srow0 = (long)b * 8256; U.ntiles = 4 * L + 5; };
    auto As = [&](int i) { U.kind = 2; U.qb = 0; const int s = i >> 2; U.h = i & 3; U.orow0 = 32768 + 64 * s; U.srow0 = 33024 + (long)s * 2112; U.ntiles = 33; };
    auto Bs = [&](int i) { U.kind = 3; U.qb = 0; const int s = i >> 3; U.h = i & 7; U.orow0 = 32768 + 64 * s; U.srow0 = 33024 + (long)s * 2112; U.ntiles = 33; };
    if (w < 94) { Ap(63 - (w >> 1), 2 * q + (w & 1)); return true; } w -= 94;
    if (w < 16) { As(16 * q + w); return true; } w -= 16;
    if (w < 16) { Ap(16 - (w >> 1), 2 * q + (w & 1)); return true; } w -= 16;
    if (w < 32) { Bs(32 * q + w); return true; } w -= 32;
    if (w < 18) { Ap(8 - (w >> 1), 2 * q + (w & 1)); return true; } w -= 18;
    if (w < 128) { Bp(31 - (w >> 2), 4 * q + (w & 3)); return true; }
    return false;
}
}

constexpr int DM = 2048, FF = 5632, NIN = 6152, NQKV = 6144;
constexpr int MA = 34816;
constexpr int M1 = 35072;
constexpr int SEQP = 8208, PSTR = 8256, SSTR = 2112, SROW_S0 = 4 * PSTR, NSR = SROW_S0 + 32 * SSTR;
constexpr size_t O_YP = 0, O_YS = O_YP + (size_t)4 * 8192 * 2048, O_AKP = O_YS + (size_t)32 * 64 * 2048, O_AVP = O_AKP + (size_t)4 * SEQP * 1024, O_BKP = O_AVP + (size_t)4 * SEQP * 1024,
                 O_BVP = O_BKP + (size_t)4 * SEQP * 1024, O_LFP = O_BVP + (size_t)4 * SEQP * 1024, O_AKS = O_LFP + (size_t)4 * SEQP * 8, O_AVS = O_AKS + (size_t)2048 * 1024,
                 O_BKS = O_AVS + (size_t)2048 * 1024, O_BVS = O_BKS + (size_t)2048 * 1024, O_LFS = O_BVS + (size_t)2048 * 1024, O_END = O_LFS + (size_t)2048 * 8;
constexpr size_t MiB = 1u << 20;
constexpr size_t WS_CTL = 0, CTL_ZERO_BYTES = 1 * MiB;
constexpr size_t WS_W13A = 1 * MiB, WS_W13B = WS_W13A + 44 * MiB, WS_W2A = WS_W13B + 44 * MiB, WS_W2B = WS_W2A + 22 * MiB, WS_WIN = WS_W2B + 22 * MiB, WS_WO = WS_WIN + 24 * MiB;
constexpr size_t WS_WF = WS_WO + 8 * MiB, WS_ROPE = WS_WF + 1 * MiB, WS_CT = WS_ROPE + 2 * MiB, WS_RESID = WS_CT + 4 * MiB;
constexpr size_t WS_XN = WS_RESID + 274 * MiB, WS_QA = WS_XN + 137 * MiB, WS_QB = WS_QA + 68 * MiB, WS_KA = WS_QB + 68 * MiB;
constexpr size_t SBUF = (size_t)NSR * 1024 * 2;
constexpr size_t WS_VA = WS_KA + SBUF, WS_KB = WS_VA + SBUF, WS_VB = WS_KB + SBUF, WS_END = WS_VB + SBUF;
constexpr size_t WS_SLAB = WS_KB + 66 * MiB;
constexpr size_t WS_H = WS_QA;
static_assert((size_t)M1 * DM * 4 <= 274 * MiB && (size_t)M1 * DM * 2 <= 137 * MiB && (size_t)MA * 1024 * 2 <= 68 * MiB && WS_H + (size_t)M1 * FF * 2 <= WS_END, "d_ws map");
static_assert((size_t)8208 * 32 * 4 <= 2 * MiB && (size_t)8 * NSR * 4 <= 4 * MiB, "d_ws map");
constexpr int CW_TMO = 0, CW_QUEUE = 1024, CW_LAM = 128, CW_PRUNE = 136, CW_SBA = 144, CW_CQ0 = 2048, CW_CQ1 = 2112, CW_CQ2 = 2176, CW_XRANK = 2560, CW_DYN = 3072, CW_BAR = 4096;
constexpr int LDS_RING = 0, LDS_CTL = 131072, LDS_SCR = 131072 + 256, LDS_BYTES = 131072 + 256 + 8192 + 2048 + 256;
static_assert(att::A_WS == LDS_SCR && att::A_QW == LDS_CTL + 16, "LDS map");

#define GAS __attribute__((address_space(1)))
#define LAS __attribute__((address_space(3)))
typedef unsigned short bf16;
typedef unsigned v4u __attribute__((ext_vector_type(4)));
typedef unsigned v2u __attribute__((ext_vector_type(2)));
typedef float f32x4 __attribute__((ext_vector_type(4)));
#define RLX_AGENT __ATOMIC_RELAXED, __HIP_MEMORY_SCOPE_AGENT
#define LDS_WAIT() asm volatile("s_waitcnt lgkmcnt(0)" ::: "memory")
__device__ __forceinline__ unsigned f2bf(float f) { unsigned u = __builtin_bit_cast(unsigned, f); return (u + 0x7fffu + ((u >> 16) & 1u)) >> 16; }
__device__ __forceinline__ unsigned pk2(float lo, float hi) { return f2bf(lo) | (f2bf(hi) << 16); }
__device__ __forceinline__ float wave_sum(float v) {
#pragma unroll
    for (int o = 1; o < 64; o <<= 1) v += __shfl_xor(v, o);
    return v;
}
#define XB_TMO      128
#define XB_XCNT(j)  (256  + 64 * (j))
#define XB_XSUB(j)  (1280 + 64 * (j))
#define XB_XGEN(j)  (2304 + 64 * (j))
#define XB_TOP      3328
#define XB_TOPGEN   3392
#define XCD_BAR_WORDS 3456
#define XB_SPIN_CAP (1u << 18)

__device__ __forceinline__ unsigned xb_ld(unsigned* p)              { return __hip_atomic_load(p, __ATOMIC_RELAXED, __HIP_MEMORY_SCOPE_AGENT); }
__device__ __forceinline__ unsigned xb_add(unsigned* p, unsigned v) { return __hip_atomic_fetch_add(p, v, __ATOMIC_RELAXED, __HIP_MEMORY_SCOPE_AGENT); }
__device__ __forceinline__ unsigned xb_xcc_id() { return (unsigned)__builtin_amdgcn_s_getreg((3 << 11) | 20) & 0xFu; }
#define XB_SPIN(cond, bar) do { unsigned _sp = 0; while (cond) { __builtin_amdgcn_s_sleep(1); \
    if ((++_sp & 255u) == 0u) { if (xb_ld(&(bar)[XB_TMO])) break; if (_sp > XB_SPIN_CAP) { atomicAdd(&(bar)[XB_TMO], 1u); break; } } } } while (0)

struct XcdBarrier {
    unsigned* bar; unsigned x;
    volatile LAS unsigned* st;
};

__device__ __forceinline__ XcdBarrier xcd_barrier_post(unsigned* bar, volatile LAS unsigned* st) {
    XcdBarrier b; b.bar = bar; b.x = xb_xcc_id(); b.st = st;
    if (threadIdx.x == 0) (void)xb_add(&bar[XB_XCNT(b.x)], 1u);
    return b;
}
__device__ __forceinline__ void xcd_barrier_complete(unsigned* bar, unsigned x, unsigned& nloc, unsigned& nx) {
    const unsigned G = gridDim.x * gridDim.y * gridDim.z;
    unsigned sum, cnt, mine, sp = 0u;
    for (;;) {
        sum = 0u; cnt = 0u; mine = 0u;
#pragma unroll
        for (unsigned j = 0; j < 16; ++j) { const unsigned c = xb_ld(&bar[XB_XCNT(j)]); sum += c; cnt += (c > 0u) ? 1u : 0u; mine = (j == x) ? c : mine; }
        if (sum == G) break;
        __builtin_amdgcn_s_sleep(1);
        if ((++sp & 255u) == 0u) { if (xb_ld(&bar[XB_TMO])) break; if (sp > XB_SPIN_CAP) { atomicAdd(&bar[XB_TMO], 1u); break; } }
    }
    nloc = mine > 0u ? mine : 1u; nx = cnt > 0u ? cnt : 1u;
}

__device__ __forceinline__ void xcd_barrier(const XcdBarrier& b) {
    asm volatile("s_waitcnt vmcnt(0)" ::: "memory");
    __syncthreads();
    if (threadIdx.x == 0) {
        unsigned* bar = b.bar;
        __builtin_amdgcn_s_waitcnt(0);
        unsigned nloc = b.st[0], nx = b.st[1];
        if (nloc == 0u) { xcd_barrier_complete(bar, b.x, nloc, nx); b.st[0] = nloc; b.st[1] = nx; }
        const unsigned old = xb_add(&bar[XB_XSUB(b.x)], 1u);
        const unsigned gen = old / nloc;
        if (old + 1u == (gen + 1u) * nloc) {
            __builtin_amdgcn_fence(__ATOMIC_RELEASE, "agent");
            asm volatile("s_waitcnt vmcnt(0)" ::: "memory");
            const unsigned og = xb_add(&bar[XB_TOP], 1u);
            const unsigned tg = og / nx;
            if (og + 1u == (tg + 1u) * nx) xb_add(&bar[XB_TOPGEN], 1u);
            else XB_SPIN(xb_ld(&bar[XB_TOPGEN]) == tg, bar);
            __builtin_amdgcn_fence(__ATOMIC_ACQUIRE, "agent");
            xb_add(&bar[XB_XGEN(b.x)], 1u);
            asm volatile("s_waitcnt vmcnt(0)" ::: "memory");
        } else {
            XB_SPIN(xb_ld(&bar[XB_XGEN(b.x)]) == gen, bar);
            __builtin_amdgcn_fence(__ATOMIC_ACQUIRE, "agent");
            asm volatile("s_waitcnt vmcnt(0)" ::: "memory");
        }
    }
    __syncthreads();
}

struct Args { const float* in[31]; float* out; unsigned char* ws; int ph_lo, ph_hi, li, pad; };
constexpr int N_PHASES = 11;
enum { I_XP = 0, I_XS, I_CAK, I_CAV, I_CBK, I_CBV, I_CLF, I_META, I_GF1, I_F1W1, I_F1W3, I_F1W2, I_GMIX, I_WIN, I_BF, I_GQA, I_GKA, I_GQB, I_GKB, I_LQ1, I_LK1, I_LQ2, I_LK2, I_GOA, I_GOB, I_WOUT, I_GF2, I_F2W1, I_F2W3, I_F2W2, I_GFIN };

__device__ __forceinline__ void transpose_item(const float* W, int ldw, int K, bf16* WT, int k0, int n0, int out_row0, LAS float* scr, int lane) {
#pragma unroll 8
    for (int i = 0; i < 32; ++i) { const int kk = 2 * i + (lane >> 5); scr[kk * 33 + (lane & 31)] = W[(size_t)(k0 + kk) * ldw + n0 + (lane & 31)]; }
    LDS_WAIT(); asm volatile("" ::: "memory");
    const int c = lane & 7;
#pragma unroll
    for (int j = 0; j < 4; ++j) { const int n = (lane >> 3) + 8 * j; const LAS float* s = scr + (8 * c) * 33 + n;
        v4u o; o.x = pk2(s[0 * 33], s[1 * 33]); o.y = pk2(s[2 * 33], s[3 * 33]); o.z = pk2(s[4 * 33], s[5 * 33]); o.w = pk2(s[6 * 33], s[7 * 33]);
        *(GAS v4u*)(WT + (size_t)(out_row0 + n) * K + k0 + 8 * c) = o; }
    LDS_WAIT(); asm volatile("" ::: "memory");
}
__device__ __forceinline__ float rms_load(const float* xrow, int lane, f32x4 (&v)[8]) {
    const GAS f32x4* xr = (const GAS f32x4*)xrow + lane; float s = 0.f;
#pragma unroll
    for (int j = 0; j < 8; ++j) { v[j] = xr[64 * j]; s += (v[j].x * v[j].x + v[j].y * v[j].y) + (v[j].z * v[j].z + v[j].w * v[j].w); }
    return __builtin_amdgcn_rsqf(wave_sum(s) * (1.0f / 2048.0f) + 1e-6f);
}
__device__ __forceinline__ void store_row_bf16(bf16* orow, int lane, const f32x4 (&v)[8]) {
    GAS v2u* o8 = (GAS v2u*)orow + lane;
#pragma unroll
    for (int j = 0; j < 8; ++j) { v2u w; w.x = pk2(v[j].x, v[j].y); w.y = pk2(v[j].z, v[j].w); o8[64 * j] = w; }
}
__device__ __forceinline__ const float* in_row(const Args& a, int R) {
    return (R < 32768) ? a.in[I_XP] + (size_t)R * DM : (R < 34816) ? a.in[I_XS] + (size_t)(R - 32768) * DM : (R < 34832) ? a.in[I_META] + (size_t)(R - 34816) * DM : nullptr;
}

__device__ __forceinline__ void build_tail_table(LAS unsigned short* tab, int M, int G, int tid) {
    pg8::TailOrder T; T.init(M, DM, G, 0, 1, 0);
    for (int i = tid; i < (M / 256) * 8; i += 512) tab[i] = 0;
    __syncthreads();
    for (int t = tid; t < T.nitems; t += 512) { pg8::Unit u; T.S.decode(T.base + t, u); tab[u.pm * 8 + u.pn] = (unsigned short)(t + 1); }
    __syncthreads();
}
template <int MODE>
__device__ __forceinline__ bool tail_fix(f32x4 (&v)[8], const LAS unsigned short* tab, const float* slabs, int R, int lane, float alpha, const float* xin) {
    const v4u tq = *(const LAS v4u*)(tab + (R >> 8) * 8);
    if ((tq.x | tq.y | tq.z | tq.w) == 0u) return false;
    const unsigned tw[4] = {tq.x, tq.y, tq.z, tq.w};
#pragma unroll
    for (int j = 0; j < 8; ++j) {
        const unsigned slot = (tw[j >> 1] >> (16 * (j & 1))) & 0xffffu;
        if (slot) {
            const GAS f32x4* sp = (const GAS f32x4*)(slabs + (size_t)(slot - 1) * 4 * 65536 + (size_t)(R & 255) * 256) + lane;
            const f32x4 s = (sp[0] + sp[16384]) + (sp[2 * 16384] + sp[3 * 16384]);
            f32x4 b = v[j];
            if (MODE == 1) b = xin ? ((const GAS f32x4*)xin)[64 * j + lane] : (f32x4){0.f, 0.f, 0.f, 0.f};
            v[j] = b + s * alpha;
        }
    }
    return true;
}
__device__ __forceinline__ void row_load(const float* xrow, int lane, f32x4 (&v)[8]) {
    const GAS f32x4* xr = (const GAS f32x4*)xrow + lane;
#pragma unroll
    for (int j = 0; j < 8; ++j) v[j] = xr[64 * j];
}
__device__ __forceinline__ void row_store(float* xrow, int lane, const f32x4 (&v)[8]) {
    GAS f32x4* xr = (GAS f32x4*)xrow + lane;
#pragma unroll
    for (int j = 0; j < 8; ++j) xr[64 * j] = v[j];
}
__device__ __forceinline__ float row_rstd(const f32x4 (&v)[8]) {
    float s = 0.f;
#pragma unroll
    for (int j = 0; j < 8; ++j) s += (v[j].x * v[j].x + v[j].y * v[j].y) + (v[j].z * v[j].z + v[j].w * v[j].w);
    return __builtin_amdgcn_rsqf(wave_sum(s) * (1.0f / 2048.0f) + 1e-6f);
}
constexpr int CV_I13 = 32 * 176, CV_I2 = 88 * 64, CV_IIN = 32 * 192, CV_IO = 32 * 64, CV_N = 4 * CV_I13 + 2 * CV_I2 + CV_IIN + CV_IO;
#define CONV_ITEM(itx) do { int r_ = (itx); LAS float* scr_ = (LAS float*)(lds + LDS_RING + wid * 16384); \
        if (r_ < 4 * CV_I13) { const int which = r_ / CV_I13; r_ -= which * CV_I13; const int kb = r_ / 176, nb = r_ % 176, n0 = 32 * nb; \
            const float* W = (const float*)(const GAS float*)a.in[which == 0 ? I_F1W1 : which == 1 ? I_F1W3 : which == 2 ? I_F2W1 : I_F2W3]; \
            transpose_item(W, FF, DM, (which < 2) ? W13A : W13B, 64 * kb, n0, (n0 >> 7) * 256 + (n0 & 127) + (which & 1) * 128, scr_, lane); break; } \
        r_ -= 4 * CV_I13; \
        if (r_ < 2 * CV_I2) { const int which = r_ / CV_I2; r_ -= which * CV_I2; const int kb = r_ / 64, nb = r_ % 64; \
            transpose_item((const float*)(const GAS float*)a.in[which ? I_F2W2 : I_F1W2], DM, FF, which ? W2B : W2A, 64 * kb, 32 * nb, 32 * nb, scr_, lane); break; } \
        r_ -= 2 * CV_I2; \
        if (r_ < CV_IIN) { const int kb = r_ / 192, nb = r_ % 192; transpose_item(INP(I_WIN), NIN, DM, WINT, 64 * kb, 32 * nb, 32 * nb, scr_, lane); break; } \
        r_ -= CV_IIN; \
        { const int kb = r_ / 64, nb = r_ % 64; transpose_item(INP(I_WOUT), DM, DM, WOT, 64 * kb, 32 * nb, 32 * nb, scr_, lane); } } while (0)
#define CONV_QUEUE(cw, lo, hi) do { for (;;) { unsigned q_ = 0; if (lane == 0) q_ = __hip_atomic_fetch_add(ctl + (cw), 4u, RLX_AGENT); \
        const int i0_ = (lo) + (int)__builtin_amdgcn_readfirstlane(q_); if (i0_ >= (hi)) break; \
        for (int k_ = 0; k_ < 4; ++k_) if (i0_ + k_ < (hi)) { CONV_ITEM(i0_ + k_); } } } while (0)
#define PH_PTRS \
    GAS unsigned char* ws_g = (GAS unsigned char*)a.ws; asm volatile("" : "+s"(ws_g)); unsigned char* ws = (unsigned char*)ws_g; \
    GAS float* out_g = (GAS float*)a.out; asm volatile("" : "+s"(out_g)); float* out = (float*)out_g;     \
    unsigned* ctl = (unsigned*)(ws + WS_CTL); (void)ctl; (void)out; \
    bf16* W13A = (bf16*)(ws + WS_W13A); bf16* W13B = (bf16*)(ws + WS_W13B); bf16* W2A = (bf16*)(ws + WS_W2A); bf16* W2B = (bf16*)(ws + WS_W2B); \
    bf16* WINT = (bf16*)(ws + WS_WIN); bf16* WOT = (bf16*)(ws + WS_WO); \
    float* GAINS = (float*)(ws + WS_WF + 512 * 1024); float* WF = (float*)(ws + WS_WF); float* ROPE = (float*)(ws + WS_ROPE); float* CT = (float*)(ws + WS_CT); float* RESID = (float*)(ws + WS_RESID); \
    bf16* XN = (bf16*)(ws + WS_XN); bf16* QA = (bf16*)(ws + WS_QA); bf16* QB = (bf16*)(ws + WS_QB); \
    bf16* KA = (bf16*)(ws + WS_KA); bf16* VA = (bf16*)(ws + WS_VA); bf16* KB = (bf16*)(ws + WS_KB); bf16* VB = (bf16*)(ws + WS_VB); bf16* HB = (bf16*)(ws + WS_H); float* SLABS = (float*)(ws + WS_SLAB); (void)SLABS; \
    (void)W13A; (void)W13B; (void)W2A; (void)W2B; (void)WINT; (void)WOT; (void)GAINS; (void)WF; (void)ROPE; (void)CT; (void)RESID; (void)XN; (void)QA; (void)QB; (void)KA; (void)VA; (void)KB; (void)VB; (void)HB
__device__ __forceinline__ int opq(int k) { asm volatile("" : "+s"(k)); return k; }
#define INP(k) ((const float*)(const GAS float*)a.in[opq(k)])
__global__ void __launch_bounds__(512, 2) fwd(Args a) {
    extern __shared__ __attribute__((aligned(16))) unsigned char lds_raw[];
    LAS unsigned char* lds = (LAS unsigned char*)lds_raw;
    const int tid = threadIdx.x, lane = tid & 63, wid = __builtin_amdgcn_readfirstlane(tid >> 6);
    const int G = gridDim.x, bx = blockIdx.x;
    const int gw = bx * 8 + wid, NGW = G * 8;
    unsigned* ctl0 = (unsigned*)(a.ws + WS_CTL);
    for (int u = tid; u < (LDS_BYTES - LDS_CTL) / 4; u += 512) ((LAS unsigned*)(lds + LDS_CTL))[u] = 0u;
    __syncthreads();
    const int lo = a.ph_lo, hi = a.ph_hi;
    XcdBarrier bar; bar.bar = ctl0 + CW_BAR + a.li * XCD_BAR_WORDS; bar.x = 0; bar.st = nullptr;
    if (hi - lo > 1) bar = xcd_barrier_post(ctl0 + CW_BAR + a.li * XCD_BAR_WORDS, (volatile LAS unsigned*)(lds + LDS_CTL));
#ifndef MK_SPLITK
#define MK_SPLITK 0
#endif
#ifndef MK_ATT_A
#define MK_ATT_A 1
#endif
#ifndef MK_ATT_B
#define MK_ATT_B 1
#endif
#ifndef MK_PHASE_MASK
#define MK_PHASE_MASK 0x7ff
#endif
#define IN(k) ((((MK_PHASE_MASK) >> (k)) & 1) && lo <= (k) && (k) < hi)
#define SEAM(k) do { if (IN(k) && IN((k) + 1)) xcd_barrier(bar); } while (0)

    if (IN(0)) {
        PH_PTRS;
#ifndef MK_P0_REP
#define MK_P0_REP 1
#endif
        for (int rep0 = 0; rep0 < MK_P0_REP; ++rep0) {
        LAS float* scr = (LAS float*)(lds + LDS_RING + wid * 16384);
        for (int it = gw; it < 2 * CV_I13; it += NGW) { CONV_ITEM(it); }
        for (int i = bx * 512 + tid; i < 512; i += G * 512) GAINS[i] = a.in[I_GQA + (i >> 7)][i & 127];
        for (int i = bx * 512 + tid; i < DM * 8; i += G * 512) WF[i] = INP(I_WIN)[(size_t)(i >> 3) * NIN + NQKV + (i & 7)];
        if (bx == 0 && wid == 0) {
            const float* q1 = INP(I_LQ1); const float* k1 = INP(I_LK1); const float* q2 = INP(I_LQ2); const float* k2 = INP(I_LK2);
            const float s1 = wave_sum(q1[lane] * k1[lane] + q1[lane + 64] * k1[lane + 64]), s2 = wave_sum(q2[lane] * k2[lane] + q2[lane + 64] * k2[lane + 64]);
            if (lane == 0) ((float*)ctl)[CW_LAM] = expf(s1) - expf(s2) + 0.2f;
            float gq = fmaxf(fabsf(INP(I_GQB)[lane]), fabsf(INP(I_GQB)[lane + 64])), gk = fmaxf(fabsf(INP(I_GKB)[lane]), fabsf(INP(I_GKB)[lane + 64]));
#pragma unroll
            for (int o = 1; o < 64; o <<= 1) { gq = fmaxf(gq, __shfl_xor(gq, o)); gk = fmaxf(gk, __shfl_xor(gk, o)); }
            if (lane == 0) ((float*)ctl)[CW_PRUNE] = 2.0f * 16.5f * gq * gk + 40.0f;
        }
        const float* xp_ = INP(I_XP); const float* xs_ = INP(I_XS); const float* mt_ = INP(I_META);
        for (int R = gw; R < M1; R += NGW) {
            const float* xr = (R < 32768) ? xp_ + (size_t)R * DM : (R < 34816) ? xs_ + (size_t)(R - 32768) * DM : (R < 34832) ? mt_ + (size_t)(R - 34816) * DM : nullptr; f32x4 v[8];
            if (xr) { const float rs = rms_load(xr, lane, v); const GAS f32x4* g = (const GAS f32x4*)INP(I_GF1) + lane;
#pragma unroll
                for (int j = 0; j < 8; ++j) v[j] = v[j] * rs * g[64 * j]; }
            else {
#pragma unroll
                for (int j = 0; j < 8; ++j) v[j] = (f32x4){0.f, 0.f, 0.f, 0.f}; }
            store_row_bf16(XN + (size_t)R * DM, lane, v);
        }
        }
    }
    SEAM(0);
    if (IN(1)) {
        PH_PTRS;
#ifndef MK_P1_REP
#define MK_P1_REP 1
#endif
        for (int rep = 0; rep < MK_P1_REP; ++rep) {
        pg8::Gemm g{XN, W13A, M1, 2 * FF, DM, DM}; pg8::StaticOrder S; S.init(M1, 2 * FF, G, bx);
        pg8::EpiSwiGLU E{HB, FF};
        pg8::gemm_phase<pg8::EpiSwiGLU, pg8::StaticOrder, true, true>(lds + LDS_RING, g, S, E);
        }
        CONV_QUEUE(CW_CQ0, 4 * CV_I13, 4 * CV_I13 + CV_I2);
    }
    SEAM(1);
    if (IN(2)) {
        PH_PTRS;
        pg8::Gemm g{HB, W2A, M1, DM, FF, FF}; pg8::StaticOrder S; S.init(M1, DM, G, bx); if (MK_SPLITK) S.nr = S.nwg / G;
        pg8::EpiResid<1> E{RESID, INP(I_XP), INP(I_XS), INP(I_META), 0.5f};
        pg8::gemm_phase<pg8::EpiResid<1>, pg8::StaticOrder, true, true>(lds + LDS_RING, g, S, E);
        pg8::Gemm g4{HB, W2A, M1, DM, FF / 4, FF}; pg8::TailOrder T; T.init(M1, DM, G, bx, 4, FF / 4);
        pg8::EpiSlab EA{SLABS};
        if (MK_SPLITK) pg8::gemm_phase<pg8::EpiSlab, pg8::TailOrder, true, true>(lds + LDS_RING, g4, T, EA);
        CONV_QUEUE(CW_CQ1, 2 * CV_I13, 4 * CV_I13);
        CONV_QUEUE(CW_CQ2, 4 * CV_I13 + CV_I2, CV_N);
    }
    SEAM(2);
    if (IN(3)) {
        PH_PTRS;
#ifndef MK_P3_REP
#define MK_P3_REP 1
#endif
        for (int rep3 = 0; rep3 < MK_P3_REP; ++rep3) {
        {
            LAS float* wft = (LAS float*)(lds + LDS_RING);
            for (int i = tid; i < DM * 8; i += 512) wft[(i & 7) * DM + (i >> 3)] = WF[i];
            __syncthreads();
        }
        LAS unsigned short* ttab = (LAS unsigned short*)(lds + LDS_SCR);
        if (MK_SPLITK) build_tail_table(ttab, M1, G, tid);
        const float* xp_ = INP(I_XP); const float* xs_ = INP(I_XS); const float* mt_ = INP(I_META);
        for (int R = gw; R < 34832; R += NGW) {
            f32x4 v[8]; row_load(RESID + (size_t)R * DM, lane, v);
            if (MK_SPLITK) { const float* xin = (R < 32768) ? xp_ + (size_t)R * DM : (R < 34816) ? xs_ + (size_t)(R - 32768) * DM : mt_ + (size_t)(R - 34816) * DM;
                if (tail_fix<1>(v, ttab, SLABS, R, lane, 0.5f, xin)) row_store(RESID + (size_t)R * DM, lane, v); }
            const float rs = row_rstd(v); const GAS f32x4* g = (const GAS f32x4*)INP(I_GMIX) + lane;
            float fb[8];
#pragma unroll
            for (int h = 0; h < 8; ++h) fb[h] = 0.f;
#pragma unroll
            for (int j = 0; j < 8; ++j) { v[j] = v[j] * rs * g[64 * j];
                const LAS f32x4* wf = (const LAS f32x4*)(lds + LDS_RING) + 64 * j + lane;
#pragma unroll
                for (int h = 0; h < 8; ++h) { const f32x4 w = wf[h * (DM / 4)]; fb[h] += (v[j].x * w.x + v[j].y * w.y) + (v[j].z * w.z + v[j].w * w.w); }
                __builtin_amdgcn_sched_barrier(0); }
            store_row_bf16(XN + (size_t)R * DM, lane, v);
            float mine = 0.f;
#pragma unroll
            for (int h = 0; h < 8; ++h) { const float t = wave_sum(fb[h]); if (lane == h) mine = t; }
            if (lane < 8) {
                const float z = mine + INP(I_BF)[lane];
                const float lf = fminf(z, 0.f) - log1pf(expf(-fabsf(z)));
                if (R < 32768) out[O_LFP + ((size_t)((R >> 13) * SEQP + 16 + (R & 8191))) * 8 + lane] = lf;
                else if (R < 34816) out[O_LFS + (size_t)(R - 32768) * 8 + lane] = lf;
                else { for (int b = 0; b < 4; ++b) out[O_LFP + ((size_t)(b * SEQP + (R - 34816))) * 8 + lane] = lf; }
            }
        }
        {
            for (int i = bx * 512 + tid; i < 4 * 4 * 48 * 128; i += G * 512) {
                const int c8 = i & 127, row = (i >> 7) % 48, bt = (i >> 7) / 48, b = bt & 3, t = bt >> 2;
                bf16* dst = (t == 0 ? KA : t == 1 ? VA : t == 2 ? KB : VB) + ((size_t)(b * PSTR + 16 + row) * 1024 + c8 * 8);
                *(GAS v4u*)dst = (v4u){0u, 0u, 0u, 0u};
            }
        }
        }
    }
    SEAM(3);
    if (IN(4)) {
        PH_PTRS;
        if (G - 1 - bx < 36 && G >= 36) {
            const int s = G - 1 - bx, head = tid & 7, seg = tid >> 3;
            const bool pr = s < 4; const int L = pr ? SEQP : SSTR, sl = pr ? 129 : 33;
            const int i0 = seg * sl, i1 = (i0 + sl < L) ? i0 + sl : L;
            const float* lfp = pr ? out + O_LFP + (size_t)s * SEQP * 8 : nullptr;
            const float* lfc = pr ? nullptr : INP(I_CLF) + (size_t)(s - 4) * 2048 * 8; const float* lfn = pr ? nullptr : out + O_LFS + (size_t)(s - 4) * 64 * 8;
#define LF_AT(i) (pr ? lfp[(size_t)(i) * 8 + head] : ((i) < 2048 ? lfc[(size_t)(i) * 8 + head] : lfn[(size_t)((i) - 2048) * 8 + head]))
            float acc = 0.f;
            for (int k = i0; k < i1; k += 16) { float v[16];
#pragma unroll
                for (int u = 0; u < 16; ++u) v[u] = (k + u < i1) ? LF_AT(k + u) : 0.f;
#pragma unroll
                for (int u = 0; u < 16; ++u) acc += v[u]; }
            LAS float* ps = (LAS float*)(lds + LDS_RING);
            ps[seg * 8 + head] = acc;
            __syncthreads();
            float run = 0.f;
            for (int q = 0; q < seg; ++q) run += ps[q * 8 + head];
            float* cth = CT + (size_t)head * NSR + (pr ? (size_t)s * PSTR : (size_t)SROW_S0 + (size_t)(s - 4) * SSTR);
            for (int k = i0; k < i1; k += 16) { float v[16];
#pragma unroll
                for (int u = 0; u < 16; ++u) v[u] = (k + u < i1) ? LF_AT(k + u) : 0.f;
#pragma unroll
                for (int u = 0; u < 16; ++u) { run += v[u]; const int i = k + u; if (i < i1) cth[pr ? (i < 16 ? i : 48 + i) : i] = run * 1.4426950408889634f; } }
#undef LF_AT
            if (pr && tid < 48 * 8) CT[(size_t)(tid & 7) * NSR + (size_t)s * PSTR + 16 + (tid >> 3)] = 0.f;
            __syncthreads();
        }
        pg8::Gemm g{XN, WINT, M1, NQKV, DM, DM}; pg8::StaticOrder S; S.init(M1, NQKV, G, bx);
        for (int i = tid; i < 512; i += 512) ((LAS float*)(lds + LDS_SCR + 8192))[i] = GAINS[i];
        __syncthreads();
        pg8::EpiQKV E{out, QA, KA, (const PG8_LAS float*)(lds + LDS_SCR + 8192), (PG8_LAS float*)(lds + LDS_SCR), (size_t)(WS_QB - WS_QA) / 2, SBUF / 2, O_AKP, O_AVP - O_AKP, O_AKS, O_AVS - O_AKS};
#ifndef MK_P4_REP
#define MK_P4_REP 1
#endif
        for (int rep4 = 0; rep4 < MK_P4_REP; ++rep4)
        pg8::gemm_phase<pg8::EpiQKV, pg8::StaticOrder, true, true>(lds + LDS_RING, g, S, E);
    }
    SEAM(4);
    if (IN(5)) {
        PH_PTRS;
        const float lam = ((const float*)ctl)[CW_LAM], prune_thr = ((const float*)ctl)[CW_PRUNE];
#ifndef MK_ATT_REP
#define MK_ATT_REP 1
#endif
        const int myq = (int)(xb_xcc_id() & 7u); int qsel = 0;
        for (;;) {
            if (tid == 0) {
                unsigned w = 0x7fffffffu; int qq = myq;
                for (; qsel < 8; ++qsel) { qq = (myq + qsel) & 7; w = __hip_atomic_fetch_add(ctl + CW_QUEUE + 64 * qq, 1u, RLX_AGENT); if (w < (unsigned)att::N_Q_UNITS) break; }
                *(volatile LAS unsigned*)(lds + att::A_QW) = (qsel < 8) ? w : 0x7fffffffu; *(volatile LAS unsigned*)(lds + att::A_QW + 4) = (unsigned)qq;
            }
            asm volatile("s_waitcnt vmcnt(0) lgkmcnt(0)" ::: "memory"); __builtin_amdgcn_s_barrier(); asm volatile("" ::: "memory");
            const int w = __builtin_amdgcn_readfirstlane(*(volatile LAS unsigned*)(lds + att::A_QW)), qq = __builtin_amdgcn_readfirstlane(*(volatile LAS unsigned*)(lds + att::A_QW + 4));
            att::UnitP U;
            if (w >= att::N_Q_UNITS || !att::decode_unit(qq, w, U)) break;
            if (MK_ATT_A && (U.kind == 0 || U.kind == 2)) att::attn_unit_a16(lds, U, QA, KA, VA, INP(I_GOA), lam, XN, INP(I_CAK), INP(I_CAV), wid, lane);
            else if (MK_ATT_B) att::attn_unit<128, true>(lds, U, QB, KB, VB, CT, INP(I_GOB), lam, prune_thr, XN, INP(I_CBK), INP(I_CBV), wid, lane);
        }
    }
    SEAM(5);
    if (IN(6)) {
        PH_PTRS;
        pg8::Gemm g{XN, WOT, MA, DM, DM, DM}; pg8::StaticOrder S; S.init(MA, DM, G, bx); if (MK_SPLITK) S.nr = S.nwg / G;
        pg8::EpiResid<0> E{RESID, nullptr, nullptr, nullptr, 1.0f};
        pg8::gemm_phase<pg8::EpiResid<0>, pg8::StaticOrder, true, true>(lds + LDS_RING, g, S, E);
        pg8::Gemm g4{XN, WOT, MA, DM, DM / 4, DM}; pg8::TailOrder T; T.init(MA, DM, G, bx, 4, DM / 4);
        pg8::EpiSlab EA{SLABS};
        if (MK_SPLITK) pg8::gemm_phase<pg8::EpiSlab, pg8::TailOrder, true, true>(lds + LDS_RING, g4, T, EA);
    }
    SEAM(6);
    if (IN(7)) {
        PH_PTRS;
#ifndef MK_P7_REP
#define MK_P7_REP 1
#endif
        static_assert(!MK_SPLITK, "two-row passes carry no tail fix-up");
        for (int R = gw; R < MA; R += 2 * NGW) {
            const int R2 = R + NGW; const bool has2 = R2 < MA;
            f32x4 v[8], w[8]; row_load(RESID + (size_t)R * DM, lane, v); if (has2) row_load(RESID + (size_t)R2 * DM, lane, w);
            const GAS f32x4* g = (const GAS f32x4*)INP(I_GF2) + lane;
            const float rs = row_rstd(v);
#pragma unroll
            for (int j = 0; j < 8; ++j) v[j] = v[j] * rs * g[64 * j];
            store_row_bf16(XN + (size_t)R * DM, lane, v);
            if (has2) { const float rs2 = row_rstd(w);
#pragma unroll
                for (int j = 0; j < 8; ++j) w[j] = w[j] * rs2 * g[64 * j];
                store_row_bf16(XN + (size_t)R2 * DM, lane, w); }
        }
    }
    SEAM(7);
    if (IN(8)) {
        PH_PTRS;
        pg8::Gemm g{XN, W13B, MA, 2 * FF, DM, DM}; pg8::StaticOrder S; S.init(MA, 2 * FF, G, bx);
        pg8::EpiSwiGLU E{HB, FF};
        pg8::gemm_phase<pg8::EpiSwiGLU, pg8::StaticOrder, true, true>(lds + LDS_RING, g, S, E);
    }
    SEAM(8);
    if (IN(9)) {
        PH_PTRS;
        pg8::Gemm g{HB, W2B, MA, DM, FF, FF}; pg8::StaticOrder S; S.init(MA, DM, G, bx); if (MK_SPLITK) S.nr = S.nwg / G;
        pg8::EpiResid<0> E{RESID, nullptr, nullptr, nullptr, 0.5f};
        pg8::gemm_phase<pg8::EpiResid<0>, pg8::StaticOrder, true, true>(lds + LDS_RING, g, S, E);
        pg8::Gemm g4{HB, W2B, MA, DM, FF / 4, FF}; pg8::TailOrder T; T.init(MA, DM, G, bx, 4, FF / 4);
        pg8::EpiSlab EA{SLABS};
        if (MK_SPLITK) pg8::gemm_phase<pg8::EpiSlab, pg8::TailOrder, true, true>(lds + LDS_RING, g4, T, EA);
    }
    SEAM(9);
    if (IN(10)) {
        PH_PTRS;
#ifndef MK_P10_REP
#define MK_P10_REP 1
#endif
        LAS unsigned short* ttab = (LAS unsigned short*)(lds + LDS_SCR);
        if (MK_SPLITK) build_tail_table(ttab, MA, G, tid);
        for (int R = gw; R < MA; R += 2 * NGW) {
            const int R2 = R + NGW; const bool has2 = R2 < MA;
            f32x4 v[8], w[8]; row_load(RESID + (size_t)R * DM, lane, v); if (has2) row_load(RESID + (size_t)R2 * DM, lane, w);
            const GAS f32x4* g = (const GAS f32x4*)INP(I_GFIN) + lane;
            const float rs = row_rstd(v);
            GAS f32x4* o = (GAS f32x4*)(out + O_YP + (size_t)R * DM) + lane;
#pragma unroll
            for (int j = 0; j < 8; ++j) o[64 * j] = v[j] * rs * g[64 * j];
            if (has2) { const float rs2 = row_rstd(w); GAS f32x4* o2 = (GAS f32x4*)(out + O_YP + (size_t)R2 * DM) + lane;
#pragma unroll
                for (int j = 0; j < 8; ++j) o2[64 * j] = w[j] * rs2 * g[64 * j]; }
        }
    }
#undef IN
#undef SEAM
}

extern "C" void kernel_launch(void* const* d_in, const int* in_sizes, int n_in, void* d_out, int out_size, void* d_ws, size_t ws_size, hipStream_t stream) {
    static int grid = 0;
    if (grid == 0) {
        if (n_in != 31 || (size_t)out_size != O_END || ws_size < WS_END) { fprintf(stderr, "kernel_launch: shape mismatch: n_in %d out %d ws %zu (need %zu)\n", n_in, out_size, ws_size, (size_t)WS_END); grid = -1; return; }
        int dev = 0, cus = 0, per_cu = 0;
        if (hipGetDevice(&dev) != hipSuccess || hipDeviceGetAttribute(&cus, hipDeviceAttributeMultiprocessorCount, dev) != hipSuccess) { grid = -1; return; }
        if (hipFuncSetAttribute((const void*)fwd, hipFuncAttributeMaxDynamicSharedMemorySize, LDS_BYTES) != hipSuccess) { fprintf(stderr, "kernel_launch: hipFuncSetAttribute failed\n"); grid = -1; return; }
        if (hipOccupancyMaxActiveBlocksPerMultiprocessor(&per_cu, (const void*)fwd, 512, LDS_BYTES) != hipSuccess || per_cu < 1) { fprintf(stderr, "kernel_launch: occupancy query says %d\n", per_cu); }
        (void)hipGetLastError();
        grid = cus;
    }
    if (grid < 0) return;
    if (hipMemsetAsync((char*)d_ws + WS_CTL, 0, CTL_ZERO_BYTES, stream) != hipSuccess) return;
    Args a{};
    for (int i = 0; i < 31; ++i) a.in[i] = (const float*)d_in[i];
    a.out = (float*)d_out; a.ws = (unsigned char*)d_ws;
#if MK_PER_PHASE
    for (int p = 0; p < N_PHASES; ++p) { a.ph_lo = p; a.ph_hi = p + 1; hipLaunchKernelGGL(fwd, dim3(grid), dim3(512), LDS_BYTES, stream, a); }
#else
#ifdef MK_PROBE_SPLIT
    a.ph_lo = 0; a.ph_hi = MK_PROBE_SPLIT + 1; a.li = 0;
    hipLaunchKernelGGL(fwd, dim3(grid), dim3(512), LDS_BYTES, stream, a);
    a.ph_lo = MK_PROBE_SPLIT; a.ph_hi = N_PHASES; a.li = 1;
    hipLaunchKernelGGL(fwd, dim3(grid), dim3(512), LDS_BYTES, stream, a);
#else
    a.ph_lo = 0; a.ph_hi = N_PHASES;
    hipLaunchKernelGGL(fwd, dim3(grid), dim3(512), LDS_BYTES, stream, a);
#endif
#endif
    const hipError_t le = hipPeekAtLastError();
    if (le != hipSuccess) fprintf(stderr, "kernel_launch: launch failed: %s\n", hipGetErrorName(le));
}
```

Measured before the change: 7.361 ms.

## Fold RMSNorms into residual GEMM epilogues and weight gains, dropping norm phases

Residual-add epilogues now also write a bf16 copy of the new residual and per-tile sum-of-squares partials, and for the first block compute the forget-gate projection with an MFMA. The RMSNorm gains are folded into the transposed weights and the per-row rstd is applied in the following GEMM epilogues through an LDS row-scale table. This removes the standalone row-normalisation passes (phase 7 and most of phase 3), which each re-read and re-wrote the full fp32 residual. The sample cache conversion is also restructured into one flat loop, and the prefetch-overlap path for inactive sample units is removed. In exchange the epilogues do more work and need extra LDS and workspace tables, and split-K is statically disallowed.

New measurement: 7.332 ms (median of 2 runs). Within noise of the previous version (-0.4%).

```diff
diff --git a/kernel.hip b/kernel.hip
--- a/kernel.hip
+++ b/kernel.hip
@@ -31,7 +31,7 @@
     }
     __host__ __device__ __forceinline__ bool next(int i, Unit& u) const {
         const long L = (long)i * G + c; if (L >= nwg || i >= nr) return false;
-        decode((int)L, u); return true;
+        decode((int)L, u); u.si = i; return true;
     }
     __device__ __forceinline__ void a_ready(const Unit&) const {}
     __device__ __forceinline__ void done(const Unit&) const {}
@@ -52,9 +52,9 @@
 constexpr int R_SMP = 32768, R_META = 34816, R_END = 34832;
 constexpr int SEQP_ = 8208, PSTR_ = 8256, SSTR_ = 2112, SROW_S0_ = 4 * 8256;
 
-struct EpiSwiGLU {
+template <bool SCALE> struct EpiSwiGLU {
     static constexpr bool PERM = true, AFTER_DRAIN = false;
-    bf16_t* H; int ldh;
+    bf16_t* H; const PG8_LAS float* RT; int ldh;
     __device__ __forceinline__ void operator()(const f32x4 (&acc)[2][2][4][2], const Unit& u, int wr, int wc, int fr, int fq) const {
         const int row0 = u.pm * BM + wr * 64 + fr, col0 = u.pn * HALF + wc * 32 + 8 * fq;
 #pragma unroll
@@ -62,11 +62,12 @@
 #pragma unroll
             for (int m = 0; m < 4; ++m) {
                 bf16_t* rowp = H + (size_t)(row0 + ai * HALF + m * 16) * ldh + col0;
+                const float rr = SCALE ? RT[u.si * 256 + ai * HALF + wr * 64 + m * 16 + fr] : 1.0f;
                 float h[8];
 #pragma unroll
                 for (int n = 0; n < 2; ++n)
 #pragma unroll
-                    for (int i = 0; i < 4; ++i) { const float g = acc[ai][0][m][n][i], up = acc[ai][1][m][n][i];
+                    for (int i = 0; i < 4; ++i) { const float g = acc[ai][0][m][n][i] * rr, up = acc[ai][1][m][n][i] * rr;
                         const float e = __builtin_amdgcn_exp2f(-1.4426950408889634f * g);
                         h[n * 4 + i] = g * __builtin_amdgcn_rcpf(1.0f + e) * up; }
                 u32x4 w; w.x = cvt_pk_bf16(h[0], h[1]); w.y = cvt_pk_bf16(h[2], h[3]); w.z = cvt_pk_bf16(h[4], h[5]); w.w = cvt_pk_bf16(h[6], h[7]);
@@ -108,6 +109,60 @@
     }
 };
 
+template <int MODE, bool FG> struct EpiResidN {
+    static constexpr bool PERM = false, AFTER_DRAIN = false;
+    float* out; const float* xp; const float* xs; const float* meta; bf16_t* side; float* ssq; float* fgp; const u32x4* wfb; PG8_LAS float* P; int ldp; float alpha;
+    __device__ __forceinline__ void operator()(const f32x4 (&acc)[2][2][4][2], const Unit& u, int wr, int wc, int fr, int fq) const {
+        const int row0 = u.pm * BM + wr * 64 + fr, col0 = u.pn * BM + wc * 32 + 4 * fq;
+        bf16x8 wf[2];
+        if constexpr (FG) {
+#pragma unroll
+            for (int bj = 0; bj < 2; ++bj) wf[bj] = __builtin_bit_cast(bf16x8, wfb[(u.pn * 8 + bj * 4 + wc) * 64 + fq * 16 + fr]);
+        }
+#pragma unroll
+        for (int ai = 0; ai < 2; ++ai) {
+            f32x4 b[4][2][2];
+#pragma unroll
+            for (int m = 0; m < 4; ++m) {
+                const int R = row0 + ai * HALF + m * 16;
+                const float* bp;
+                if (MODE == 0) bp = out + (size_t)R * 2048 + col0;
+                else bp = (R < R_SMP) ? xp + (size_t)R * 2048 + col0 : (R < R_META) ? xs + (size_t)(R - R_SMP) * 2048 + col0 : (R < R_END) ? meta + (size_t)(R - R_META) * 2048 + col0 : nullptr;
+#pragma unroll
+                for (int bj = 0; bj < 2; ++bj)
+#pragma unroll
+                    for (int n = 0; n < 2; ++n) { b[m][bj][n] = (f32x4){0.f, 0.f, 0.f, 0.f}; if (MODE == 0 || bp) b[m][bj][n] = *(const f32x4*)(bp + bj * HALF + n * 16); }
+            }
+            __builtin_amdgcn_sched_barrier(0);
+#pragma unroll
+            for (int m = 0; m < 4; ++m) {
+                const int R = row0 + ai * HALF + m * 16;
+                float* op = out + (size_t)R * 2048 + col0; bf16_t* sp = side + (size_t)R * 2048 + col0;
+                float s = 0.f; f32x4 fg = (f32x4){0.f, 0.f, 0.f, 0.f};
+#pragma unroll
+                for (int bj = 0; bj < 2; ++bj) {
+                    u32x2 w[2];
+#pragma unroll
+                    for (int n = 0; n < 2; ++n) { const f32x4 v = b[m][bj][n] + acc[ai][bj][m][n] * alpha;
+                        *(f32x4*)(op + bj * HALF + n * 16) = v; s += (v[0] * v[0] + v[1] * v[1]) + (v[2] * v[2] + v[3] * v[3]);
+                        w[n].x = cvt_pk_bf16(v[0], v[1]); w[n].y = cvt_pk_bf16(v[2], v[3]); *(u32x2*)(sp + bj * HALF + n * 16) = w[n]; }
+                    if constexpr (FG) { u32x4 aw; aw.x = w[0].x; aw.y = w[0].y; aw.z = w[1].x; aw.w = w[1].y;
+                        fg = __builtin_amdgcn_mfma_f32_16x16x32_bf16(wf[bj], __builtin_bit_cast(bf16x8, aw), fg, 0, 0, 0); }
+                }
+                s += __shfl_xor(s, 16); s += __shfl_xor(s, 32);
+                if (fq == 0) P[(ai * HALF + wr * 64 + m * 16 + fr) * 4 + wc] = s;
+                if constexpr (FG) { if (fq < 2) *(f32x4*)(fgp + ((size_t)(u.pn * 4 + wc) * ldp + R) * 8 + 4 * fq) = fg; }
+            }
+            __builtin_amdgcn_sched_barrier(0);
+        }
+        asm volatile("s_waitcnt lgkmcnt(0)" ::: "memory"); __builtin_amdgcn_s_barrier(); asm volatile("" ::: "memory");
+        {
+            const int wid = wr * 4 + wc, lane = fq * 16 + fr;
+            if (lane < 32) { const int row = wid * 32 + lane; const f32x4 q = *(const PG8_LAS f32x4*)(P + row * 4); ssq[(size_t)u.pn * ldp + u.pm * BM + row] = (q[0] + q[1]) + (q[2] + q[3]); }
+        }
+    }
+};
+
 struct EpiSlab {
     static constexpr bool PERM = false, AFTER_DRAIN = false;
     float* slabs;
@@ -126,9 +181,10 @@
 
 struct EpiQKV {
     static constexpr bool PERM = false, AFTER_DRAIN = false;
-    float* out; bf16_t* QA; bf16_t* KA; const PG8_LAS float* gains; PG8_LAS float* P;
+    float* out; bf16_t* QA; bf16_t* KA; const PG8_LAS float* gains; PG8_LAS float* P; const PG8_LAS float* RT;
     size_t q_stride, s_stride, o_p0, o_pstride, o_s0, o_sstride;
     __device__ __forceinline__ void operator()(const f32x4 (&acc)[2][2][4][2], const Unit& u, int wr, int wc, int fr, int fq) const {
+        asm volatile("" : "+v"(fr), "+v"(fq));
         const int grp = u.pn >> 2, tcol = (u.pn & 3) * 256;
         const bool normed = (grp != 2 && grp != 5), roped = grp < 2, isq = (grp == 0 || grp == 3);
         if (normed) {
@@ -158,19 +214,17 @@
         const size_t o_p = o_p0 + (size_t)(sidx_ < 0 ? 0 : sidx_) * o_pstride;
         const size_t o_s = o_s0 + (size_t)(sidx_ < 0 ? 0 : sidx_) * o_sstride;
         const int colw = tcol + wc * 32 + 4 * fq;
-        float rinv[4];
-#pragma unroll
-        for (int i = 0; i < 4; ++i) rinv[i] = __builtin_amdgcn_exp2f(-(float)(4 * fq + i) * (18.931568569324174f / 16.0f)) * 0.15915494309189535f;
 #pragma unroll
         for (int ai = 0; ai < 2; ++ai)
 #pragma unroll
             for (int m = 0; m < 4; ++m) {
                 const int R = u.pm * BM + ai * HALF + wr * 64 + m * 16 + fr;
-                float rstd2[2] = {1.f, 1.f};
+                const float rr = RT[u.si * 256 + ai * HALF + wr * 64 + m * 16 + fr];
+                float rstd2[2] = {rr, rr};
                 if (normed) {
 #pragma unroll
                     for (int bj = 0; bj < 2; ++bj) { const f32x4 q = *(const PG8_LAS f32x4*)(P + ((ai * HALF + wr * 64 + m * 16 + fr) * 2 + bj) * 4);
-                        rstd2[bj] = __builtin_amdgcn_rsqf(((q[0] + q[1]) + (q[2] + q[3])) * (1.0f / 128.0f) + 1e-6f); }
+                        rstd2[bj] = rr * __builtin_amdgcn_rsqf(((q[0] + q[1]) + (q[2] + q[3])) * (rr * rr * (1.0f / 128.0f)) + 1e-6f); }
                 }
                 if (R < R_END) {
                 f32x4 cs = (f32x4){1.f, 1.f, 1.f, 1.f}, sn = (f32x4){0.f, 0.f, 0.f, 0.f};
@@ -178,7 +232,8 @@
                     const int pos = (R < R_SMP) ? 16 + (R & 8191) : (R < R_META) ? 2048 + (R & 63) : (R - R_META);
                     const float fp = (float)pos;
 #pragma unroll
-                    for (int i = 0; i < 4; ++i) { float rev = fp * rinv[i]; rev = __builtin_amdgcn_fractf(rev); cs[i] = __builtin_amdgcn_cosf(rev); sn[i] = __builtin_amdgcn_sinf(rev); }
+                    for (int i = 0; i < 4; ++i) { float rev = fp * (__builtin_amdgcn_exp2f(-(float)(4 * fq + i) * (18.931568569324174f / 16.0f)) * 0.15915494309189535f);
+                        rev = __builtin_amdgcn_fractf(rev); cs[i] = __builtin_amdgcn_cosf(rev); sn[i] = __builtin_amdgcn_sinf(rev); }
                 }
 #pragma unroll
                 for (int bj = 0; bj < 2; ++bj) {
@@ -710,15 +765,22 @@
         const int sub = pi >> 5, rem = pi & 31, kk = (sub >> 2) * 8 + (rem >> 2), cc = (sub & 3) * 32 + ((rem & 3) ^ (((sub >> 2) & 1) << 1)) * 8;
         const int k = (kk & ~0xC) | ((kk & 4) << 1) | ((kk & 8) >> 1); vofs[i] = (unsigned)(k * 1024 + cc) * 2u;
     }
-    const float* ck = nullptr; const float* cv = nullptr; bf16* dk = nullptr; bf16* dv = nullptr;
     if (sample) {
         const int sidx = (int)((U.srow0 - 33024) / 2112);
-        ck = cacheK + (size_t)sidx * 2048 * 1024 + kcol; cv = cacheV + (size_t)sidx * 2048 * 1024 + vcol;
-        dk = (bf16*)Kg + (size_t)U.srow0 * 1024 + kcol; dv = (bf16*)Vg + (size_t)U.srow0 * 1024 + vcol;
-        asm volatile("" : "+s"(ck), "+s"(cv), "+s"(dk), "+s"(dv));
+        const float* ck = cacheK + (size_t)sidx * 2048 * 1024 + kcol; const float* cv = cacheV + (size_t)sidx * 2048 * 1024 + vcol;
+        bf16* dk = (bf16*)Kg + (size_t)U.srow0 * 1024 + kcol; bf16* dv = (bf16*)Vg + (size_t)U.srow0 * 1024 + vcol;
+        constexpr int PR = 16 * NS, NP = 2048 * PR;
         const int tid = wid * 64 + lane;
-        conv_tile<32, 8>(ck, cv, dk, dv, 0, tid, 512);
-        conv_tile<32, 8>(ck, cv, dk, dv, 1, tid, 512);
+        for (int p0 = tid; p0 < 2 * NP; p0 += 512 * 8) {
+            f32x4 x[16];
+#pragma unroll
+            for (int u = 0; u < 8; ++u) { const int p = p0 + u * 512; const int q = p & (NP - 1); const float* src = ((p < NP) ? ck : cv) + (size_t)(q / PR) * 1024 + (q % PR) * 8;
+                x[2 * u] = *(const f32x4*)src; x[2 * u + 1] = *(const f32x4*)(src + 4); }
+#pragma unroll
+            for (int u = 0; u < 8; ++u) { const int p = p0 + u * 512; const int q = p & (NP - 1); bf16* dst = ((p < NP) ? dk : dv) + (size_t)(q / PR) * 1024 + (q % PR) * 8;
+                u32x4 w = {cvtpk(x[2 * u][0], x[2 * u][1]), cvtpk(x[2 * u][2], x[2 * u][3]), cvtpk(x[2 * u + 1][0], x[2 * u + 1][1]), cvtpk(x[2 * u + 1][2], x[2 * u + 1][3])};
+                *(u32x4*)dst = w; }
+        }
         asm volatile("s_waitcnt vmcnt(0)" ::: "memory"); __builtin_amdgcn_s_barrier();
         __builtin_amdgcn_fence(__ATOMIC_ACQUIRE, "agent"); asm volatile("s_waitcnt vmcnt(0)" ::: "memory");
     }
@@ -729,20 +791,6 @@
             __builtin_amdgcn_global_load_lds((const unsigned*)(kbase + _to + _ks * 256 + kofs[_i]), (ALAS unsigned*)(lds + (s) * STAGE + _ks * 16384 + (wid + 8 * _i) * 1024), 16, 0, 0); \
         _Pragma("unroll") for (int _vs = 0; _vs < NS; ++_vs) _Pragma("unroll") for (int _i = 0; _i < 2; ++_i) \
             __builtin_amdgcn_global_load_lds((const unsigned*)(vbase + _to + _vs * 256 + vofs[_i]), (ALAS unsigned*)(lds + (s) * STAGE + (NS + _vs) * 16384 + (wid + 8 * _i) * 1024), 16, 0, 0); } while (0)
-    if (sample && !active) {
-        const int ct = ((wid >> 2) * 2 + (wid & 3) - 2) * 64 + lane;
-        A16_ISSUE(0, 0);
-        for (int j = 0; j < U.ntiles; ++j) {
-            const int s = j & 1;
-            asm volatile("s_waitcnt vmcnt(0)" ::: "memory"); __builtin_amdgcn_s_barrier(); asm volatile("" ::: "memory");
-            if (j + 1 < U.ntiles) A16_ISSUE(j + 1, s ^ 1);
-            asm volatile("" : "+s"(ck), "+s"(cv), "+s"(dk), "+s"(dv));
-            if (j + 2 < 32) { conv_tile<32, 8>(ck, cv, dk, dv, j + 2, ct, 512); conv_tile<32, 8>(ck, cv, dk, dv, j + 2, ct + 256, 512); }
-        }
-        asm volatile("s_waitcnt vmcnt(0) lgkmcnt(0)" ::: "memory");
-        __builtin_amdgcn_s_barrier(); __builtin_amdgcn_s_barrier(); __builtin_amdgcn_s_barrier();
-        return;
-    }
     bf16x8 qf[2][4];
     if (active) {
 #pragma unroll
@@ -888,10 +936,15 @@
 constexpr size_t WS_VA = WS_KA + SBUF, WS_KB = WS_VA + SBUF, WS_VB = WS_KB + SBUF, WS_END = WS_VB + SBUF;
 constexpr size_t WS_SLAB = WS_KB + 66 * MiB;
 constexpr size_t WS_H = WS_QA;
+constexpr size_t WS_XN2 = WS_QA, WS_H2 = WS_KA;
+constexpr size_t WS_FGP = WS_W13A, WS_SSQ1 = WS_W13A + 40 * MiB, WS_SSQ2 = WS_W13A + 42 * MiB;
+constexpr size_t WS_WFB = WS_WF + 256 * 1024;
+static_assert((size_t)MA * DM * 2 <= 136 * MiB && WS_H2 + (size_t)MA * FF * 2 <= WS_KB && (size_t)32 * M1 * 8 * 4 <= 40 * MiB && (size_t)8 * M1 * 4 <= 2 * MiB && WS_SSQ2 + 2 * MiB <= WS_W13B, "d_ws map");
 static_assert((size_t)M1 * DM * 4 <= 274 * MiB && (size_t)M1 * DM * 2 <= 137 * MiB && (size_t)MA * 1024 * 2 <= 68 * MiB && WS_H + (size_t)M1 * FF * 2 <= WS_END, "d_ws map");
 static_assert((size_t)8208 * 32 * 4 <= 2 * MiB && (size_t)8 * NSR * 4 <= 4 * MiB, "d_ws map");
 constexpr int CW_TMO = 0, CW_QUEUE = 1024, CW_LAM = 128, CW_PRUNE = 136, CW_SBA = 144, CW_CQ0 = 2048, CW_CQ1 = 2112, CW_CQ2 = 2176, CW_XRANK = 2560, CW_DYN = 3072, CW_BAR = 4096;
-constexpr int LDS_RING = 0, LDS_CTL = 131072, LDS_SCR = 131072 + 256, LDS_BYTES = 131072 + 256 + 8192 + 2048 + 256;
+constexpr int LDS_RING = 0, LDS_CTL = 131072, LDS_SCR = 131072 + 256, LDS_RT = 131072 + 256 + 8192 + 2048 + 256, LDS_BYTES = LDS_RT + 14 * 1024;
+static_assert(LDS_SCR + 24 * 1024 <= LDS_BYTES && LDS_BYTES <= 160 * 1024, "LDS map");
 static_assert(att::A_WS == LDS_SCR && att::A_QW == LDS_CTL + 16, "LDS map");
 
 #define GAS __attribute__((address_space(1)))
@@ -981,9 +1034,9 @@
 constexpr int N_PHASES = 11;
 enum { I_XP = 0, I_XS, I_CAK, I_CAV, I_CBK, I_CBV, I_CLF, I_META, I_GF1, I_F1W1, I_F1W3, I_F1W2, I_GMIX, I_WIN, I_BF, I_GQA, I_GKA, I_GQB, I_GKB, I_LQ1, I_LK1, I_LQ2, I_LK2, I_GOA, I_GOB, I_WOUT, I_GF2, I_F2W1, I_F2W3, I_F2W2, I_GFIN };
 
-__device__ __forceinline__ void transpose_item(const float* W, int ldw, int K, bf16* WT, int k0, int n0, int out_row0, LAS float* scr, int lane) {
+__device__ __forceinline__ void transpose_item(const float* W, int ldw, int K, bf16* WT, int k0, int n0, int out_row0, LAS float* scr, int lane, const float* gk = nullptr) {
 #pragma unroll 8
-    for (int i = 0; i < 32; ++i) { const int kk = 2 * i + (lane >> 5); scr[kk * 33 + (lane & 31)] = W[(size_t)(k0 + kk) * ldw + n0 + (lane & 31)]; }
+    for (int i = 0; i < 32; ++i) { const int kk = 2 * i + (lane >> 5); float w = W[(size_t)(k0 + kk) * ldw + n0 + (lane & 31)]; if (gk) w *= gk[k0 + kk]; scr[kk * 33 + (lane & 31)] = w; }
     LDS_WAIT(); asm volatile("" ::: "memory");
     const int c = lane & 7;
 #pragma unroll
@@ -1052,12 +1105,12 @@
 #define CONV_ITEM(itx) do { int r_ = (itx); LAS float* scr_ = (LAS float*)(lds + LDS_RING + wid * 16384); \
         if (r_ < 4 * CV_I13) { const int which = r_ / CV_I13; r_ -= which * CV_I13; const int kb = r_ / 176, nb = r_ % 176, n0 = 32 * nb; \
             const float* W = (const float*)(const GAS float*)a.in[which == 0 ? I_F1W1 : which == 1 ? I_F1W3 : which == 2 ? I_F2W1 : I_F2W3]; \
-            transpose_item(W, FF, DM, (which < 2) ? W13A : W13B, 64 * kb, n0, (n0 >> 7) * 256 + (n0 & 127) + (which & 1) * 128, scr_, lane); break; } \
+            transpose_item(W, FF, DM, (which < 2) ? W13A : W13B, 64 * kb, n0, (n0 >> 7) * 256 + (n0 & 127) + (which & 1) * 128, scr_, lane, (which < 2) ? nullptr : INP(I_GF2)); break; } \
         r_ -= 4 * CV_I13; \
         if (r_ < 2 * CV_I2) { const int which = r_ / CV_I2; r_ -= which * CV_I2; const int kb = r_ / 64, nb = r_ % 64; \
             transpose_item((const float*)(const GAS float*)a.in[which ? I_F2W2 : I_F1W2], DM, FF, which ? W2B : W2A, 64 * kb, 32 * nb, 32 * nb, scr_, lane); break; } \
         r_ -= 2 * CV_I2; \
-        if (r_ < CV_IIN) { const int kb = r_ / 192, nb = r_ % 192; transpose_item(INP(I_WIN), NIN, DM, WINT, 64 * kb, 32 * nb, 32 * nb, scr_, lane); break; } \
+        if (r_ < CV_IIN) { const int kb = r_ / 192, nb = r_ % 192; transpose_item(INP(I_WIN), NIN, DM, WINT, 64 * kb, 32 * nb, 32 * nb, scr_, lane, INP(I_GMIX)); break; } \
         r_ -= CV_IIN; \
         { const int kb = r_ / 64, nb = r_ % 64; transpose_item(INP(I_WOUT), DM, DM, WOT, 64 * kb, 32 * nb, 32 * nb, scr_, lane); } } while (0)
 #define CONV_QUEUE(cw, lo, hi) do { for (;;) { unsigned q_ = 0; if (lane == 0) q_ = __hip_atomic_fetch_add(ctl + (cw), 4u, RLX_AGENT); \
@@ -1072,7 +1125,22 @@
     float* GAINS = (float*)(ws + WS_WF + 512 * 1024); float* WF = (float*)(ws + WS_WF); float* ROPE = (float*)(ws + WS_ROPE); float* CT = (float*)(ws + WS_CT); float* RESID = (float*)(ws + WS_RESID); \
     bf16* XN = (bf16*)(ws + WS_XN); bf16* QA = (bf16*)(ws + WS_QA); bf16* QB = (bf16*)(ws + WS_QB); \
     bf16* KA = (bf16*)(ws + WS_KA); bf16* VA = (bf16*)(ws + WS_VA); bf16* KB = (bf16*)(ws + WS_KB); bf16* VB = (bf16*)(ws + WS_VB); bf16* HB = (bf16*)(ws + WS_H); float* SLABS = (float*)(ws + WS_SLAB); (void)SLABS; \
+    bf16* XN2 = (bf16*)(ws + WS_XN2); bf16* HB2 = (bf16*)(ws + WS_H2); float* FGP = (float*)(ws + WS_FGP); float* SSQ1 = (float*)(ws + WS_SSQ1); float* SSQ2 = (float*)(ws + WS_SSQ2); v4u* WFB = (v4u*)(ws + WS_WFB); \
+    (void)XN2; (void)HB2; (void)FGP; (void)SSQ1; (void)SSQ2; (void)WFB; \
     (void)W13A; (void)W13B; (void)W2A; (void)W2B; (void)WINT; (void)WOT; (void)GAINS; (void)WF; (void)ROPE; (void)CT; (void)RESID; (void)XN; (void)QA; (void)QB; (void)KA; (void)VA; (void)KB; (void)VB; (void)HB
+template <int NMAX> __device__ __forceinline__ void rt_build(const pg8::StaticOrder& S, const float* ssq, LAS float* RT, LAS int* pml, int tid) {
+    if (tid < NMAX) { pg8::Unit u; pml[tid] = S.next(tid, u) ? u.pm : -1; }
+    __syncthreads();
+    const int row = tid & 255, kh = tid >> 8;
+    float s[NMAX / 2][8];
+#pragma unroll
+    for (int j = 0; j < NMAX / 2; ++j) { const int pm = pml[2 * j + kh]; const GAS float* p = (const GAS float*)ssq + (size_t)(pm < 0 ? 0 : pm) * 256 + row;
+#pragma unroll
+        for (int q = 0; q < 8; ++q) s[j][q] = p[(size_t)q * M1]; }
+#pragma unroll
+    for (int j = 0; j < NMAX / 2; ++j) RT[(2 * j + kh) * 256 + row] = __builtin_amdgcn_rsqf((((s[j][0] + s[j][1]) + (s[j][2] + s[j][3])) + ((s[j][4] + s[j][5]) + (s[j][6] + s[j][7]))) * (1.0f / 2048.0f) + 1e-6f);
+    __syncthreads();
+}
 __device__ __forceinline__ int opq(int k) { asm volatile("" : "+s"(k)); return k; }
 #define INP(k) ((const float*)(const GAS float*)a.in[opq(k)])
 __global__ void __launch_bounds__(512, 2) fwd(Args a) {
@@ -1111,7 +1179,12 @@
         LAS float* scr = (LAS float*)(lds + LDS_RING + wid * 16384);
         for (int it = gw; it < 2 * CV_I13; it += NGW) { CONV_ITEM(it); }
         for (int i = bx * 512 + tid; i < 512; i += G * 512) GAINS[i] = a.in[I_GQA + (i >> 7)][i & 127];
-        for (int i = bx * 512 + tid; i < DM * 8; i += G * 512) WF[i] = INP(I_WIN)[(size_t)(i >> 3) * NIN + NQKV + (i & 7)];
+        for (int i = bx * 512 + tid; i < 64 * 64; i += G * 512) {
+            const int blk = i >> 6, c = i & 15, g4 = (i >> 4) & 3; float w[8];
+#pragma unroll
+            for (int j = 0; j < 8; ++j) { const int k = 32 * blk + (j < 4 ? 4 * g4 + j : 12 + 4 * g4 + j); w[j] = (c < 8) ? INP(I_WIN)[(size_t)k * NIN + NQKV + c] * INP(I_GMIX)[k] : 0.f; }
+            v4u o; o.x = pk2(w[0], w[1]); o.y = pk2(w[2], w[3]); o.z = pk2(w[4], w[5]); o.w = pk2(w[6], w[7]); *(GAS v4u*)(WFB + i) = o;
+        }
         if (bx == 0 && wid == 0) {
             const float* q1 = INP(I_LQ1); const float* k1 = INP(I_LK1); const float* q2 = INP(I_LQ2); const float* k2 = INP(I_LK2);
             const float s1 = wave_sum(q1[lane] * k1[lane] + q1[lane + 64] * k1[lane + 64]), s2 = wave_sum(q2[lane] * k2[lane] + q2[lane + 64] * k2[lane + 64]);
@@ -1142,8 +1215,8 @@
 #endif
         for (int rep = 0; rep < MK_P1_REP; ++rep) {
         pg8::Gemm g{XN, W13A, M1, 2 * FF, DM, DM}; pg8::StaticOrder S; S.init(M1, 2 * FF, G, bx);
-        pg8::EpiSwiGLU E{HB, FF};
-        pg8::gemm_phase<pg8::EpiSwiGLU, pg8::StaticOrder, true, true>(lds + LDS_RING, g, S, E);
+        pg8::EpiSwiGLU<false> E{HB, nullptr, FF};
+        pg8::gemm_phase<pg8::EpiSwiGLU<false>, pg8::StaticOrder, true, true>(lds + LDS_RING, g, S, E);
         }
         CONV_QUEUE(CW_CQ0, 4 * CV_I13, 4 * CV_I13 + CV_I2);
     }
@@ -1151,8 +1224,8 @@
     if (IN(2)) {
         PH_PTRS;
         pg8::Gemm g{HB, W2A, M1, DM, FF, FF}; pg8::StaticOrder S; S.init(M1, DM, G, bx); if (MK_SPLITK) S.nr = S.nwg / G;
-        pg8::EpiResid<1> E{RESID, INP(I_XP), INP(I_XS), INP(I_META), 0.5f};
-        pg8::gemm_phase<pg8::EpiResid<1>, pg8::StaticOrder, true, true>(lds + LDS_RING, g, S, E);
+        pg8::EpiResidN<1, true> E{RESID, INP(I_XP), INP(I_XS), INP(I_META), XN, SSQ1, FGP, (const pg8::u32x4*)WFB, (PG8_LAS float*)(lds + LDS_SCR), M1, 0.5f};
+        pg8::gemm_phase<pg8::EpiResidN<1, true>, pg8::StaticOrder, true, true>(lds + LDS_RING, g, S, E);
         pg8::Gemm g4{HB, W2A, M1, DM, FF / 4, FF}; pg8::TailOrder T; T.init(M1, DM, G, bx, 4, FF / 4);
         pg8::EpiSlab EA{SLABS};
         if (MK_SPLITK) pg8::gemm_phase<pg8::EpiSlab, pg8::TailOrder, true, true>(lds + LDS_RING, g4, T, EA);
@@ -1162,43 +1235,24 @@
     SEAM(2);
     if (IN(3)) {
         PH_PTRS;
-#ifndef MK_P3_REP
-#define MK_P3_REP 1
-#endif
-        for (int rep3 = 0; rep3 < MK_P3_REP; ++rep3) {
-        {
-            LAS float* wft = (LAS float*)(lds + LDS_RING);
-            for (int i = tid; i < DM * 8; i += 512) wft[(i & 7) * DM + (i >> 3)] = WF[i];
-            __syncthreads();
-        }
-        LAS unsigned short* ttab = (LAS unsigned short*)(lds + LDS_SCR);
-        if (MK_SPLITK) build_tail_table(ttab, M1, G, tid);
-        const float* xp_ = INP(I_XP); const float* xs_ = INP(I_XS); const float* mt_ = INP(I_META);
-        for (int R = gw; R < 34832; R += NGW) {
-            f32x4 v[8]; row_load(RESID + (size_t)R * DM, lane, v);
-            if (MK_SPLITK) { const float* xin = (R < 32768) ? xp_ + (size_t)R * DM : (R < 34816) ? xs_ + (size_t)(R - 32768) * DM : mt_ + (size_t)(R - 34816) * DM;
-                if (tail_fix<1>(v, ttab, SLABS, R, lane, 0.5f, xin)) row_store(RESID + (size_t)R * DM, lane, v); }
-            const float rs = row_rstd(v); const GAS f32x4* g = (const GAS f32x4*)INP(I_GMIX) + lane;
-            float fb[8];
-#pragma unroll
-            for (int h = 0; h < 8; ++h) fb[h] = 0.f;
-#pragma unroll
-            for (int j = 0; j < 8; ++j) { v[j] = v[j] * rs * g[64 * j];
-                const LAS f32x4* wf = (const LAS f32x4*)(lds + LDS_RING) + 64 * j + lane;
-#pragma unroll
-                for (int h = 0; h < 8; ++h) { const f32x4 w = wf[h * (DM / 4)]; fb[h] += (v[j].x * w.x + v[j].y * w.y) + (v[j].z * w.z + v[j].w * w.w); }
-                __builtin_amdgcn_sched_barrier(0); }
-            store_row_bf16(XN + (size_t)R * DM, lane, v);
-            float mine = 0.f;
-#pragma unroll
-            for (int h = 0; h < 8; ++h) { const float t = wave_sum(fb[h]); if (lane == h) mine = t; }
-            if (lane < 8) {
-                const float z = mine + INP(I_BF)[lane];
-                const float lf = fminf(z, 0.f) - log1pf(expf(-fabsf(z)));
-                if (R < 32768) out[O_LFP + ((size_t)((R >> 13) * SEQP + 16 + (R & 8191))) * 8 + lane] = lf;
-                else if (R < 34816) out[O_LFS + (size_t)(R - 32768) * 8 + lane] = lf;
-                else { for (int b = 0; b < 4; ++b) out[O_LFP + ((size_t)(b * SEQP + (R - 34816))) * 8 + lane] = lf; }
-            }
+        static_assert(!MK_SPLITK, "the folded norms take whole tiles from the residual epilogues");
+        for (int it = bx * 512 + tid; it < 34832 * 8; it += G * 512) {
+            const int R = it >> 3, h = it & 7;
+            const GAS float* sp = (const GAS float*)SSQ1 + R; const GAS float* fp = (const GAS float*)FGP + (size_t)R * 8 + h;
+            float sq[8], fz[32];
+#pragma unroll
+            for (int q = 0; q < 8; ++q) sq[q] = sp[(size_t)q * M1];
+#pragma unroll
+            for (int q = 0; q < 32; ++q) fz[q] = fp[(size_t)q * M1 * 8];
+            float zs = 0.f;
+#pragma unroll
+            for (int q = 0; q < 32; ++q) zs += fz[q];
+            const float rs = __builtin_amdgcn_rsqf((((sq[0] + sq[1]) + (sq[2] + sq[3])) + ((sq[4] + sq[5]) + (sq[6] + sq[7]))) * (1.0f / 2048.0f) + 1e-6f);
+            const float z = zs * rs + a.in[I_BF][h];
+            const float lf = fminf(z, 0.f) - log1pf(expf(-fabsf(z)));
+            if (R < 32768) out[O_LFP + ((size_t)((R >> 13) * SEQP + 16 + (R & 8191))) * 8 + h] = lf;
+            else if (R < 34816) out[O_LFS + (size_t)(R - 32768) * 8 + h] = lf;
+            else { for (int b = 0; b < 4; ++b) out[O_LFP + ((size_t)(b * SEQP + (R - 34816))) * 8 + h] = lf; }
         }
         {
             for (int i = bx * 512 + tid; i < 4 * 4 * 48 * 128; i += G * 512) {
@@ -1206,7 +1260,6 @@
                 bf16* dst = (t == 0 ? KA : t == 1 ? VA : t == 2 ? KB : VB) + ((size_t)(b * PSTR + 16 + row) * 1024 + c8 * 8);
                 *(GAS v4u*)dst = (v4u){0u, 0u, 0u, 0u};
             }
-        }
         }
     }
     SEAM(3);
@@ -1243,7 +1296,8 @@
         pg8::Gemm g{XN, WINT, M1, NQKV, DM, DM}; pg8::StaticOrder S; S.init(M1, NQKV, G, bx);
         for (int i = tid; i < 512; i += 512) ((LAS float*)(lds + LDS_SCR + 8192))[i] = GAINS[i];
         __syncthreads();
-        pg8::EpiQKV E{out, QA, KA, (const PG8_LAS float*)(lds + LDS_SCR + 8192), (PG8_LAS float*)(lds + LDS_SCR), (size_t)(WS_QB - WS_QA) / 2, SBUF / 2, O_AKP, O_AVP - O_AKP, O_AKS, O_AVS - O_AKS};
+        rt_build<14>(S, SSQ1, (LAS float*)(lds + LDS_RT), (LAS int*)(lds + LDS_RING), tid);
+        pg8::EpiQKV E{out, QA, KA, (const PG8_LAS float*)(lds + LDS_SCR + 8192), (PG8_LAS float*)(lds + LDS_SCR), (const PG8_LAS float*)(lds + LDS_RT), (size_t)(WS_QB - WS_QA) / 2, SBUF / 2, O_AKP, O_AVP - O_AKP, O_AKS, O_AVS - O_AKS};
 #ifndef MK_P4_REP
 #define MK_P4_REP 1
 #endif
@@ -1276,47 +1330,27 @@
     if (IN(6)) {
         PH_PTRS;
         pg8::Gemm g{XN, WOT, MA, DM, DM, DM}; pg8::StaticOrder S; S.init(MA, DM, G, bx); if (MK_SPLITK) S.nr = S.nwg / G;
-        pg8::EpiResid<0> E{RESID, nullptr, nullptr, nullptr, 1.0f};
-        pg8::gemm_phase<pg8::EpiResid<0>, pg8::StaticOrder, true, true>(lds + LDS_RING, g, S, E);
+        pg8::EpiResidN<0, false> E{RESID, nullptr, nullptr, nullptr, XN2, SSQ2, nullptr, nullptr, (PG8_LAS float*)(lds + LDS_SCR), M1, 1.0f};
+        pg8::gemm_phase<pg8::EpiResidN<0, false>, pg8::StaticOrder, true, true>(lds + LDS_RING, g, S, E);
         pg8::Gemm g4{XN, WOT, MA, DM, DM / 4, DM}; pg8::TailOrder T; T.init(MA, DM, G, bx, 4, DM / 4);
         pg8::EpiSlab EA{SLABS};
         if (MK_SPLITK) pg8::gemm_phase<pg8::EpiSlab, pg8::TailOrder, true, true>(lds + LDS_RING, g4, T, EA);
     }
     SEAM(6);
-    if (IN(7)) {
-        PH_PTRS;
-#ifndef MK_P7_REP
-#define MK_P7_REP 1
-#endif
-        static_assert(!MK_SPLITK, "two-row passes carry no tail fix-up");
-        for (int R = gw; R < MA; R += 2 * NGW) {
-            const int R2 = R + NGW; const bool has2 = R2 < MA;
-            f32x4 v[8], w[8]; row_load(RESID + (size_t)R * DM, lane, v); if (has2) row_load(RESID + (size_t)R2 * DM, lane, w);
-            const GAS f32x4* g = (const GAS f32x4*)INP(I_GF2) + lane;
-            const float rs = row_rstd(v);
-#pragma unroll
-            for (int j = 0; j < 8; ++j) v[j] = v[j] * rs * g[64 * j];
-            store_row_bf16(XN + (size_t)R * DM, lane, v);
-            if (has2) { const float rs2 = row_rstd(w);
-#pragma unroll
-                for (int j = 0; j < 8; ++j) w[j] = w[j] * rs2 * g[64 * j];
-                store_row_bf16(XN + (size_t)R2 * DM, lane, w); }
-        }
-    }
-    SEAM(7);
     if (IN(8)) {
         PH_PTRS;
-        pg8::Gemm g{XN, W13B, MA, 2 * FF, DM, DM}; pg8::StaticOrder S; S.init(MA, 2 * FF, G, bx);
-        pg8::EpiSwiGLU E{HB, FF};
-        pg8::gemm_phase<pg8::EpiSwiGLU, pg8::StaticOrder, true, true>(lds + LDS_RING, g, S, E);
+        pg8::Gemm g{XN2, W13B, MA, 2 * FF, DM, DM}; pg8::StaticOrder S; S.init(MA, 2 * FF, G, bx);
+        rt_build<24>(S, SSQ2, (LAS float*)(lds + LDS_SCR), (LAS int*)(lds + LDS_RING), tid);
+        pg8::EpiSwiGLU<true> E{HB2, (const PG8_LAS float*)(lds + LDS_SCR), FF};
+        pg8::gemm_phase<pg8::EpiSwiGLU<true>, pg8::StaticOrder, true, true>(lds + LDS_RING, g, S, E);
     }
     SEAM(8);
     if (IN(9)) {
         PH_PTRS;
-        pg8::Gemm g{HB, W2B, MA, DM, FF, FF}; pg8::StaticOrder S; S.init(MA, DM, G, bx); if (MK_SPLITK) S.nr = S.nwg / G;
+        pg8::Gemm g{HB2, W2B, MA, DM, FF, FF}; pg8::StaticOrder S; S.init(MA, DM, G, bx); if (MK_SPLITK) S.nr = S.nwg / G;
         pg8::EpiResid<0> E{RESID, nullptr, nullptr, nullptr, 0.5f};
         pg8::gemm_phase<pg8::EpiResid<0>, pg8::StaticOrder, true, true>(lds + LDS_RING, g, S, E);
-        pg8::Gemm g4{HB, W2B, MA, DM, FF / 4, FF}; pg8::TailOrder T; T.init(MA, DM, G, bx, 4, FF / 4);
+        pg8::Gemm g4{HB2, W2B, MA, DM, FF / 4, FF}; pg8::TailOrder T; T.init(MA, DM, G, bx, 4, FF / 4);
         pg8::EpiSlab EA{SLABS};
         if (MK_SPLITK) pg8::gemm_phase<pg8::EpiSlab, pg8::TailOrder, true, true>(lds + LDS_RING, g4, T, EA);
     }
@@ -1355,6 +1389,7 @@
         if (hipOccupancyMaxActiveBlocksPerMultiprocessor(&per_cu, (const void*)fwd, 512, LDS_BYTES) != hipSuccess || per_cu < 1) { fprintf(stderr, "kernel_launch: occupancy query says %d\n", per_cu); }
         (void)hipGetLastError();
         grid = cus;
+        if ((137 * 24 + grid - 1) / grid > 14 || (136 * 44 + grid - 1) / grid > 24) { fprintf(stderr, "kernel_launch: %d CUs: row-scale tables too small\n", grid); grid = -1; return; }
     }
     if (grid < 0) return;
     if (hipMemsetAsync((char*)d_ws + WS_CTL, 0, CTL_ZERO_BYTES, stream) != hipSuccess) return;
```
